# Kernel optimization log

Measured on AMD Instinct MI355X. Metric: run time of the kernel, lower is better.

Reference implementation:

```python
"""Hybrid bidirectional encoder layer (Hymba-style parallel head groups) applied to two request batches with shared weights.

Inputs : x_prompt (BATCH, SEQ, D_MODEL), x_sample (DEC_BATCH, DEC_SEQ, D_MODEL), plus all layer weights.
Outputs: (y_prompt (BATCH, SEQ, D_MODEL), y_sample (DEC_BATCH, DEC_SEQ, D_MODEL)).

Per layer: h = RMSNorm(x); one combined input projection whose columns are split into
  [S5 input u | MLA query latent | MLA kv latent | MLA shared rotary key];
  head group A: bidirectional S5 diagonal complex SSM (groups of 16 channels, 64-dim state each) + GLU;
  head group B: multi-head latent attention with decoupled rotary key, dense bidirectional;
  each group output RMS-normalised, concatenated, one output projection, residual add;
  then RMSNorm -> gated MLP with centred depthwise conv (width 3) -> residual add.
Final RMSNorm.
"""
import math
import jax
import jax.numpy as jnp
from jax import lax


D_MODEL = 4096
BATCH = 2
SEQ = 8192
DEPTH = 1
DEC_BATCH = 2
DEC_SEQ = 4096

MIX_WIDTH = D_MODEL
SSM_WIDTH = MIX_WIDTH // 2
SSM_GROUP = 16
SSM_GROUPS = SSM_WIDTH // SSM_GROUP
SSM_STATE = 64
ATTN_WIDTH = MIX_WIDTH - SSM_WIDTH
V_HEAD_DIM = 128
N_HEADS = ATTN_WIDTH // V_HEAD_DIM
QK_NOPE_DIM = 128
QK_ROPE_DIM = 64
Q_LORA_RANK = 896
KV_LORA_RANK = 512
IN_COLS = SSM_WIDTH + Q_LORA_RANK + KV_LORA_RANK + QK_ROPE_DIM
D_FF = 11008
CONV_WIDTH = 3
Q_BLOCK = 128
ROPE_THETA = 10000.0
EPS = 1e-6


def rms_norm(x, g):
    xf = x.astype(jnp.float32)
    xf = xf * lax.rsqrt(jnp.mean(xf * xf, axis=-1, keepdims=True) + EPS)
    return (xf * g.astype(jnp.float32)).astype(x.dtype)


def rope_tables(length):
    inv = 1.0 / (ROPE_THETA ** (jnp.arange(0, QK_ROPE_DIM, 2, dtype=jnp.float32) / QK_ROPE_DIM))
    ang = jnp.arange(length, dtype=jnp.float32)[:, None] * inv[None, :]
    return jnp.cos(ang)[:, None, :], jnp.sin(ang)[:, None, :]


def apply_rope(x, cos, sin):
    xf = x.astype(jnp.float32)
    half = QK_ROPE_DIM // 2
    x1, x2 = xf[..., :half], xf[..., half:]
    return jnp.concatenate([x1 * cos - x2 * sin, x2 * cos + x1 * sin], axis=-1).astype(x.dtype)


def _ssm_combine(earlier, later):
    a_i, b_i = earlier
    a_j, b_j = later
    return a_j * a_i, a_j * b_i + b_j


def s5_mixer(u, a_re, a_im, b_re, b_im, c_re, c_im, log_dt, d_skip, glu_w):
    bsz, length, _ = u.shape
    uf = u.astype(jnp.float32).reshape(bsz, length, SSM_GROUPS, SSM_GROUP)
    lam = lax.complex(a_re.astype(jnp.float32), a_im.astype(jnp.float32))
    dt = jnp.exp(log_dt.astype(jnp.float32))[..., None]
    abar = jnp.exp(lam * dt)
    bmat = lax.complex(b_re.astype(jnp.float32), b_im.astype(jnp.float32))
    bbar = ((abar - 1.0) / lam)[..., None] * bmat
    cmat = lax.complex(c_re.astype(jnp.float32), c_im.astype(jnp.float32))
    uc = uf.astype(jnp.complex64)
    y = d_skip.astype(jnp.float32) * uf
    for direction in range(2):
        bu = jnp.einsum('blgh,gph->blgp', uc, bbar[direction])
        a_el = jnp.broadcast_to(abar[direction], bu.shape)
        _, states = lax.associative_scan(_ssm_combine, (a_el, bu), reverse=(direction == 1), axis=1)
        y = y + jnp.real(jnp.einsum('blgp,ghp->blgh', states, cmat[direction]))
    y = y.reshape(bsz, length, SSM_WIDTH).astype(u.dtype)
    g = jax.nn.gelu(y)
    return g * jax.nn.sigmoid(g @ glu_w)


def mla_mixer(q_lat, kv_lat, k_rope_raw, q_norm_g, w_q_up, kv_norm_g, w_kv_up):
    bsz, length, _ = q_lat.shape
    q = (rms_norm(q_lat, q_norm_g) @ w_q_up).reshape(bsz, length, N_HEADS, QK_NOPE_DIM + QK_ROPE_DIM)
    kv = (rms_norm(kv_lat, kv_norm_g) @ w_kv_up).reshape(bsz, length, N_HEADS, QK_NOPE_DIM + V_HEAD_DIM)
    cos, sin = rope_tables(length)
    q_nope = q[..., :QK_NOPE_DIM]
    q_rope = apply_rope(q[..., QK_NOPE_DIM:], cos, sin)
    k_nope = kv[..., :QK_NOPE_DIM]
    v = kv[..., QK_NOPE_DIM:]
    k_rope = apply_rope(k_rope_raw[:, :, None, :], cos, sin)[:, :, 0, :]
    qb = min(Q_BLOCK, length)
    nb = length // qb
    qn_blocks = q_nope.reshape(bsz, nb, qb, N_HEADS, QK_NOPE_DIM).swapaxes(0, 1)
    qr_blocks = q_rope.reshape(bsz, nb, qb, N_HEADS, QK_ROPE_DIM).swapaxes(0, 1)
    scale = (QK_NOPE_DIM + QK_ROPE_DIM) ** -0.5

    def attend(blk):
        qn, qr = blk
        s = jnp.einsum('bqhd,bkhd->bhqk', qn, k_nope) + jnp.einsum('bqhr,bkr->bhqk', qr, k_rope)
        p = jax.nn.softmax(s.astype(jnp.float32) * scale, axis=-1).astype(v.dtype)
        return jnp.einsum('bhqk,bkhd->bqhd', p, v)

    out = lax.map(attend, (qn_blocks, qr_blocks))
    return out.swapaxes(0, 1).reshape(bsz, length, ATTN_WIDTH)


def conv_ffn(h, w_up, w_gate, conv_w, conv_b, w_down):
    up = h @ w_up
    pad = jnp.pad(up, ((0, 0), (1, 1), (0, 0)))
    up = pad[:, :-2] * conv_w[0] + pad[:, 1:-1] * conv_w[1] + pad[:, 2:] * conv_w[2] + conv_b
    return (jax.nn.silu(up) * (h @ w_gate)) @ w_down


def encode(x, w_in, norm_mix_g, ssm_a_re, ssm_a_im, ssm_b_re, ssm_b_im, ssm_c_re, ssm_c_im,
           ssm_log_dt, ssm_d, ssm_glu_w, q_norm_g, w_q_up, kv_norm_g, w_kv_up, ssm_out_norm_g,
           attn_out_norm_g, w_out, norm_ffn_g, w_ffn_up, w_ffn_gate, ffn_conv_w, ffn_conv_b,
           w_ffn_down, norm_final_g):
    o1 = SSM_WIDTH
    o2 = o1 + Q_LORA_RANK
    o3 = o2 + KV_LORA_RANK
    for l in range(DEPTH):
        h = rms_norm(x, norm_mix_g[l])
        proj = h @ w_in[l]
        ssm_out = s5_mixer(proj[..., :o1], ssm_a_re[l], ssm_a_im[l], ssm_b_re[l], ssm_b_im[l],
                           ssm_c_re[l], ssm_c_im[l], ssm_log_dt[l], ssm_d[l], ssm_glu_w[l])
        attn_out = mla_mixer(proj[..., o1:o2], proj[..., o2:o3], proj[..., o3:],
                             q_norm_g[l], w_q_up[l], kv_norm_g[l], w_kv_up[l])
        merged = jnp.concatenate([rms_norm(ssm_out, ssm_out_norm_g[l]),
                                  rms_norm(attn_out, attn_out_norm_g[l])], axis=-1)
        x = x + merged @ w_out[l]
        x = x + conv_ffn(rms_norm(x, norm_ffn_g[l]), w_ffn_up[l], w_ffn_gate[l],
                         ffn_conv_w[l], ffn_conv_b[l], w_ffn_down[l])
    return rms_norm(x, norm_final_g)


def setup_inputs(seed: int = 0) -> dict:
    key = jax.random.key(seed)
    ks = jax.random.split(key, 32)
    f32 = jnp.float32

    def nrm(k, shape, scale):
        return jax.random.normal(k, shape, f32) * scale

    def gain(k, shape):
        return 1.0 + 0.02 * jax.random.normal(k, shape, f32)

    a_re = -0.5 + 0.01 * jax.random.normal(ks[4], (DEPTH, 2, SSM_GROUPS, SSM_STATE), f32)
    a_im = math.pi * jnp.arange(SSM_STATE, dtype=f32) + 0.01 * jax.random.normal(ks[5], (DEPTH, 2, SSM_GROUPS, SSM_STATE), f32)
    log_dt = jax.random.uniform(ks[10], (DEPTH, 2, SSM_GROUPS), f32, math.log(0.001), math.log(0.1))
    return {
        'x_prompt': jax.random.normal(ks[0], (BATCH, SEQ, D_MODEL), f32),
        'x_sample': jax.random.normal(ks[1], (DEC_BATCH, DEC_SEQ, D_MODEL), f32),
        'w_in': nrm(ks[2], (DEPTH, D_MODEL, IN_COLS), D_MODEL ** -0.5),
        'norm_mix_g': gain(ks[3], (DEPTH, D_MODEL)),
        'ssm_a_re': a_re,
        'ssm_a_im': a_im,
        'ssm_b_re': nrm(ks[6], (DEPTH, 2, SSM_GROUPS, SSM_STATE, SSM_GROUP), (2 * SSM_GROUP) ** -0.5),
        'ssm_b_im': nrm(ks[7], (DEPTH, 2, SSM_GROUPS, SSM_STATE, SSM_GROUP), (2 * SSM_GROUP) ** -0.5),
        'ssm_c_re': nrm(ks[8], (DEPTH, 2, SSM_GROUPS, SSM_GROUP, SSM_STATE), (2 * SSM_STATE) ** -0.5),
        'ssm_c_im': nrm(ks[9], (DEPTH, 2, SSM_GROUPS, SSM_GROUP, SSM_STATE), (2 * SSM_STATE) ** -0.5),
        'ssm_log_dt': log_dt,
        'ssm_d': nrm(ks[11], (DEPTH, SSM_GROUPS, SSM_GROUP), 1.0),
        'ssm_glu_w': nrm(ks[12], (DEPTH, SSM_WIDTH, SSM_WIDTH), SSM_WIDTH ** -0.5),
        'q_norm_g': gain(ks[13], (DEPTH, Q_LORA_RANK)),
        'w_q_up': nrm(ks[14], (DEPTH, Q_LORA_RANK, N_HEADS * (QK_NOPE_DIM + QK_ROPE_DIM)), Q_LORA_RANK ** -0.5),
        'kv_norm_g': gain(ks[15], (DEPTH, KV_LORA_RANK)),
        'w_kv_up': nrm(ks[16], (DEPTH, KV_LORA_RANK, N_HEADS * (QK_NOPE_DIM + V_HEAD_DIM)), KV_LORA_RANK ** -0.5),
        'ssm_out_norm_g': gain(ks[17], (DEPTH, SSM_WIDTH)),
        'attn_out_norm_g': gain(ks[18], (DEPTH, ATTN_WIDTH)),
        'w_out': nrm(ks[19], (DEPTH, MIX_WIDTH, D_MODEL), MIX_WIDTH ** -0.5),
        'norm_ffn_g': gain(ks[20], (DEPTH, D_MODEL)),
        'w_ffn_up': nrm(ks[21], (DEPTH, D_MODEL, D_FF), D_MODEL ** -0.5),
        'w_ffn_gate': nrm(ks[22], (DEPTH, D_MODEL, D_FF), D_MODEL ** -0.5),
        'ffn_conv_w': nrm(ks[23], (DEPTH, CONV_WIDTH, D_FF), CONV_WIDTH ** -0.5),
        'ffn_conv_b': nrm(ks[24], (DEPTH, D_FF), 0.02),
        'w_ffn_down': nrm(ks[25], (DEPTH, D_FF, D_MODEL), D_FF ** -0.5),
        'norm_final_g': gain(ks[26], (D_MODEL,)),
    }


def reference(x_prompt, x_sample, w_in, norm_mix_g, ssm_a_re, ssm_a_im, ssm_b_re, ssm_b_im,
              ssm_c_re, ssm_c_im, ssm_log_dt, ssm_d, ssm_glu_w, q_norm_g, w_q_up, kv_norm_g,
              w_kv_up, ssm_out_norm_g, attn_out_norm_g, w_out, norm_ffn_g, w_ffn_up, w_ffn_gate,
              ffn_conv_w, ffn_conv_b, w_ffn_down, norm_final_g):
    y_prompt = encode(x_prompt, w_in, norm_mix_g, ssm_a_re, ssm_a_im, ssm_b_re, ssm_b_im, ssm_c_re,
                      ssm_c_im, ssm_log_dt, ssm_d, ssm_glu_w, q_norm_g, w_q_up, kv_norm_g, w_kv_up,
                      ssm_out_norm_g, attn_out_norm_g, w_out, norm_ffn_g, w_ffn_up, w_ffn_gate,
                      ffn_conv_w, ffn_conv_b, w_ffn_down, norm_final_g)
    y_sample = encode(x_sample, w_in, norm_mix_g, ssm_a_re, ssm_a_im, ssm_b_re, ssm_b_im, ssm_c_re,
                      ssm_c_im, ssm_log_dt, ssm_d, ssm_glu_w, q_norm_g, w_q_up, kv_norm_g, w_kv_up,
                      ssm_out_norm_g, attn_out_norm_g, w_out, norm_ffn_g, w_ffn_up, w_ffn_gate,
                      ffn_conv_w, ffn_conv_b, w_ffn_down, norm_final_g)
    return (y_prompt, y_sample)
```

## Files before the change

kernel.hip:

```cpp
#include <hip/hip_runtime.h>
#include <hip/hip_bf16.h>
#include <cstdio>
#include <cstdint>

namespace pg8 {
#define PG8_LAS __attribute__((address_space(3)))
typedef unsigned short bf16_t;
typedef short bf16x8 __attribute__((ext_vector_type(8)));
typedef float f32x4 __attribute__((ext_vector_type(4)));
typedef float f32x2 __attribute__((ext_vector_type(2)));
typedef unsigned u32x4 __attribute__((ext_vector_type(4)));
typedef unsigned u32x2 __attribute__((ext_vector_type(2)));
constexpr int BM = 256, BK = 64, HALF = 128, HTB = HALF * BK * 2  , STAGE_BYTES = 8 * HTB, NXCD = 8, WGM = 8;

__host__ __device__ __forceinline__ int lds_byte(int r, int c) { const int st = (r >> 4) * 2 + (c >> 5), rr = r & 15, cc = c & 31, ob = rr * 64 + cc * 2; return st * 1024 + (ob ^ (((ob >> 9) & 1) << 5)); }
__host__ __device__ __forceinline__ void stage_rc(int b, int& R, int& C) { const int st = b / 1024, sb = b % 1024, swz = sb ^ (((sb >> 9) & 1) << 5); R = (st >> 1) * 16 + swz / 64; C = (st & 1) * 32 + (swz % 64) / 2; }
__host__ __device__ __forceinline__ int perm32(int rho) { const int n = rho >> 4, i = rho & 15; return 8 * (i >> 2) + 4 * n + (i & 3); }

struct Unit { int pm, pn; };
struct Gemm { const bf16_t* A; const bf16_t* Bt; int lda, ldb, K; };

struct StaticOrder {
    int nM, nN, nwg, G, c;
    __host__ __device__ void init(int M, int N, int G_, int c_) { nM = M / BM; nN = N / BM; nwg = nM * nN; G = G_; c = c_; }
    __host__ __device__ bool next(int i, Unit& u) const {
        const long L = (long)i * G + c; if (L >= nwg) return false;
        int wgid = (int)L; { const int q = nwg / NXCD, r = nwg % NXCD, xcd = wgid % NXCD, off = wgid / NXCD; wgid = (xcd < r ? xcd * (q + 1) : r * (q + 1) + (xcd - r) * q) + off; }
        const int nig = WGM * nN, gid = wgid / nig, fm = gid * WGM, gsz = (nM - fm) < WGM ? (nM - fm) : WGM;
        u.pm = fm + ((wgid % nig) % gsz); u.pn = (wgid % nig) / gsz; return true;
    }
};
struct ZeroOrder { int n, G, c; __host__ __device__ bool next(int i, Unit& u) const { const long L = (long)i * G + c; if (L >= n) return false; u.pm = 0; u.pn = 0; return true; } };
struct RangeOrder { int base, n, nN; __host__ __device__ bool next(int i, Unit& u) const { if (i >= n) return false; const int L = base + i; u.pm = L / nN; u.pn = L % nN; return true; } };
struct GroupOrder {
    int n, per, G, c;
    __host__ __device__ bool next(int i, Unit& u) const { const long L = (long)i * G + c; if (L >= n) return false; u.pm = (int)L; u.pn = (int)L / per; return true; }
};

__device__ __forceinline__ unsigned cvt_pk_bf16(float lo, float hi) { unsigned r; asm volatile("v_cvt_pk_bf16_f32 %0, %1, %2" : "=v"(r) : "v"(lo), "v"(hi)); return r; }
__device__ __forceinline__ u32x4 pack8(const f32x4 a, const f32x4 b) { u32x4 w; w.x = cvt_pk_bf16(a[0], a[1]); w.y = cvt_pk_bf16(a[2], a[3]); w.z = cvt_pk_bf16(b[0], b[1]); w.w = cvt_pk_bf16(b[2], b[3]); return w; }

template <class Epi, class Sched>
__device__ __forceinline__ void gemm_phase(PG8_LAS unsigned char* lds, const Gemm g, const Sched& S, const Epi& E, int tid_in) {
    int tid_l = tid_in; asm volatile("" : "+v"(tid_l));
    const int tid = tid_l, wid = __builtin_amdgcn_readfirstlane(tid >> 6), lane = tid & 63, wr = wid >> 2, wc = wid & 3, fr = lane & 15, fq = lane >> 4;
    const int K = g.K, nt = K / BK;
    unsigned voffA[2], voffB[2];
#pragma unroll
    for (int i = 0; i < 2; ++i) { int R, C; stage_rc(tid * 16 + i * 8192, R, C); const int Rb = Epi::PERM ? ((R & ~31) + perm32(R & 31)) : R;
        voffA[i] = (unsigned)(R * g.lda + C) * 2u; voffB[i] = (unsigned)(Rb * g.ldb + C) * 2u; }
    asm volatile("" : "+v"(voffA[0]), "+v"(voffA[1]), "+v"(voffB[0]), "+v"(voffB[1]));
    const size_t kstep = (size_t)(BK * 2);
    const size_t hstepA = (size_t)HALF * g.lda * 2, hstepB = (size_t)HALF * g.ldb * 2;
    const size_t tstepA = 2 * hstepA, tstepB = 2 * hstepB;
    const unsigned ldsw = (unsigned)wid * 1024u;
    const int aoff = lds_byte(wr * 64 + fr, fq * 8), boff = lds_byte(wc * 32 + fr, fq * 8);
#define PG8_SA(b, h) (((b) * 2 + (h)) * HTB)
#define PG8_SB(b, h) ((4 + (b) * 2 + (h)) * HTB)
#define PG8_STAGE(bufoff, gbase, voff) do { _Pragma("unroll") for (int _i = 0; _i < 2; ++_i) \
        __builtin_amdgcn_global_load_lds((const unsigned*)((const char*)(gbase) + (voff)[_i]), (PG8_LAS unsigned*)(lds + (bufoff) + ldsw + _i * 8192), 16, 0, 0); } while (0)
#define PG8_LDA(dst, b, h) do { _Pragma("unroll") for (int m = 0; m < 4; ++m) _Pragma("unroll") for (int k = 0; k < 2; ++k) dst[m][k] = *(const PG8_LAS bf16x8*)(lds + PG8_SA(b, h) + aoff + m * 2048 + k * 1024); } while (0)
#define PG8_LDB(dst, b, h) do { _Pragma("unroll") for (int n = 0; n < 2; ++n) _Pragma("unroll") for (int k = 0; k < 2; ++k) dst[n][k] = *(const PG8_LAS bf16x8*)(lds + PG8_SB(b, h) + boff + n * 2048 + k * 1024); } while (0)
#define PG8_MMA(ai, bj, At, Bt) do { __builtin_amdgcn_s_setprio(1); _Pragma("unroll") for (int m = 0; m < 4; ++m) _Pragma("unroll") for (int n = 0; n < 2; ++n) _Pragma("unroll") for (int k = 0; k < 2; ++k) \
        acc[ai][bj][m][n] = __builtin_amdgcn_mfma_f32_16x16x32_bf16(Bt[n][k], At[m][k], acc[ai][bj][m][n], 0, 0, 0); __builtin_amdgcn_s_setprio(0); } while (0)
#define PG8_WAIT_V(n) asm volatile("s_waitcnt vmcnt(" #n ")" ::: "memory")
#define PG8_WAIT_L(n) asm volatile("s_waitcnt lgkmcnt(" #n ")" ::: "memory")
#define PG8_BAR __builtin_amdgcn_s_barrier()
#define PG8_SCHED __builtin_amdgcn_sched_barrier(0)
    Unit cur, nxt; int ui = 0;
    if (!S.next(0, cur)) return;
    f32x4 acc[2][2][4][2];
#pragma unroll
    for (int a = 0; a < 2; ++a)
#pragma unroll
        for (int b = 0; b < 2; ++b)
#pragma unroll
            for (int m = 0; m < 4; ++m)
#pragma unroll
                for (int n = 0; n < 2; ++n) acc[a][b][m][n] = (f32x4){0.f, 0.f, 0.f, 0.f};
    bf16x8 At[4][2], B0[2][2], B1[2][2];
    const char* cA = (const char*)g.A + (size_t)cur.pm * tstepA; const char* cB = (const char*)g.Bt + (size_t)cur.pn * tstepB;
    PG8_STAGE(PG8_SB(0, 0), cB, voffB); PG8_STAGE(PG8_SB(0, 1), cB + hstepB, voffB); PG8_STAGE(PG8_SA(0, 0), cA, voffA); PG8_STAGE(PG8_SA(0, 1), cA + hstepA, voffA);
    if (wr == 1) PG8_BAR;
    PG8_WAIT_V(2); PG8_BAR;
    PG8_STAGE(PG8_SB(1, 0), cB + kstep, voffB); PG8_STAGE(PG8_SA(1, 0), cA + kstep, voffA); PG8_STAGE(PG8_SB(1, 1), cB + hstepB + kstep, voffB);
    PG8_WAIT_V(6); PG8_BAR;
    for (;;) {
        const bool has_next = S.next(ui + 1, nxt);
        const char* nA = has_next ? (const char*)g.A + (size_t)nxt.pm * tstepA : cA; const char* nB = has_next ? (const char*)g.Bt + (size_t)nxt.pn * tstepB : cB;
#pragma unroll 1
        for (int t = 0; t < nt; t += 2) {
            const bool last = (t == nt - 2);
            if constexpr (Epi::MIDK) { if (t == (nt >> 1)) E.midk(acc, cur, wr, fr); }
            const char* a1 = cA + (size_t)(t + 1) * kstep;
            const char* a2 = last ? nA : cA + (size_t)(t + 2) * kstep; const char* b2 = last ? nB : cB + (size_t)(t + 2) * kstep;
            const char* a3 = a2 + kstep; const char* b3 = b2 + kstep;
            PG8_LDB(B0, 0, 0); PG8_LDB(B1, 0, 1); PG8_SCHED; PG8_LDA(At, 0, 0); PG8_STAGE(PG8_SA(1, 1), a1 + hstepA, voffA);
            PG8_WAIT_V(8); PG8_WAIT_L(0); PG8_BAR; PG8_MMA(0, 0, At, B0); PG8_MMA(0, 1, At, B1); PG8_BAR; PG8_SCHED;
            PG8_LDA(At, 0, 1); PG8_STAGE(PG8_SB(0, 0), b2, voffB); PG8_STAGE(PG8_SB(0, 1), b2 + hstepB, voffB); PG8_STAGE(PG8_SA(0, 0), a2, voffA);
            PG8_WAIT_V(8); PG8_WAIT_L(0); PG8_BAR; PG8_MMA(1, 0, At, B0); PG8_MMA(1, 1, At, B1); PG8_BAR; PG8_SCHED;
            PG8_LDB(B0, 1, 0); PG8_LDB(B1, 1, 1); PG8_SCHED; PG8_LDA(At, 1, 0); PG8_STAGE(PG8_SA(0, 1), a2 + hstepA, voffA);
            PG8_WAIT_V(8); PG8_WAIT_L(0); PG8_BAR; PG8_MMA(0, 0, At, B0); PG8_MMA(0, 1, At, B1); PG8_BAR; PG8_SCHED;
            PG8_LDA(At, 1, 1); PG8_STAGE(PG8_SB(1, 0), b3, voffB); PG8_STAGE(PG8_SB(1, 1), b3 + hstepB, voffB); PG8_STAGE(PG8_SA(1, 0), a3, voffA);
            PG8_WAIT_V(8); PG8_WAIT_L(0); PG8_BAR; PG8_MMA(1, 0, At, B0); PG8_MMA(1, 1, At, B1); PG8_BAR; PG8_SCHED;
        }
        if (wr == 0) PG8_BAR;
        E(acc, cur, wr, wc, fr, fq);
        if (!has_next) break;
#pragma unroll
        for (int a = 0; a < 2; ++a)
#pragma unroll
            for (int b = 0; b < 2; ++b)
#pragma unroll
                for (int m = 0; m < 4; ++m)
#pragma unroll
                    for (int n = 0; n < 2; ++n) acc[a][b][m][n] = (f32x4){0.f, 0.f, 0.f, 0.f};
        cur = nxt; cA = nA; cB = nB; ++ui;
        if (wr == 1) PG8_BAR;
    }
    PG8_WAIT_V(0);
    PG8_BAR;
#undef PG8_SA
#undef PG8_SB
#undef PG8_STAGE
#undef PG8_LDA
#undef PG8_LDB
#undef PG8_MMA
#undef PG8_WAIT_V
#undef PG8_WAIT_L
#undef PG8_BAR
#undef PG8_SCHED
}
}

constexpr int T = 24576, DM = 4096, DFF = 11008;
constexpr int NCHUNK = T / 16;
constexpr int QLAT = 896, KVLAT = 512, QW = 3072, KVW = 4096, MIXW = 2048;
constexpr float EPS = 1e-6f;
__device__ __forceinline__ int pos_of(int r) { return r < 16384 ? (r & 8191) : (r & 4095); }
__device__ __forceinline__ int len_of(int r) { return r < 16384 ? 8192 : 4096; }

typedef unsigned short bf16;
#define GAS __attribute__((address_space(1)))
#define LAS __attribute__((address_space(3)))
typedef unsigned v4u __attribute__((ext_vector_type(4)));
typedef unsigned v2u __attribute__((ext_vector_type(2)));
typedef float f32x4 __attribute__((ext_vector_type(4)));
typedef float f32x2 __attribute__((ext_vector_type(2)));
typedef short bf16x8 __attribute__((ext_vector_type(8)));

__device__ __forceinline__ unsigned f2bf(float f) { unsigned u = __builtin_bit_cast(unsigned, f); return (u + 0x7fffu + ((u >> 16) & 1u)) >> 16; }
__device__ __forceinline__ unsigned pk2(float lo, float hi) { return f2bf(lo) | (f2bf(hi) << 16); }
__device__ __forceinline__ float bf2f(unsigned short b) { return __builtin_bit_cast(float, (unsigned)b << 16); }
__device__ __forceinline__ float bflo(unsigned w) { return __builtin_bit_cast(float, w << 16); }
__device__ __forceinline__ float bfhi(unsigned w) { return __builtin_bit_cast(float, w & 0xffff0000u); }
__device__ __forceinline__ float sigmoidf_fast(float x) { return __builtin_amdgcn_rcpf(1.0f + __builtin_amdgcn_exp2f(-1.4426950408889634f * x)); }
__device__ __forceinline__ float gelu_tanh(float y) { const float in = 1.5957691216057308f * (y + 0.044715f * y * y * y); return y * sigmoidf_fast(in); }

namespace pg8 {
#define EPI_ROWS const int row0 = u.pm * 256 + wr * 64 + fr
__device__ __forceinline__ float sq8(const f32x4 a, const f32x4 b) { return (a[0] * a[0] + a[1] * a[1]) + (a[2] * a[2] + a[3] * a[3]) + (b[0] * b[0] + b[1] * b[1]) + (b[2] * b[2] + b[3] * b[3]); }
__device__ __forceinline__ float red_fq(float s) { s += __shfl_xor(s, 16); s += __shfl_xor(s, 32); return s; }

__device__ __forceinline__ f32x4 rope4(const f32x4 v, const f32x4 cs) { f32x4 o; o[0] = v[0] * cs[0] - v[1] * cs[1]; o[1] = v[1] * cs[0] + v[0] * cs[1]; o[2] = v[2] * cs[2] - v[3] * cs[3]; o[3] = v[3] * cs[2] + v[2] * cs[3]; return o; }

#define LAUNDER(p) asm volatile("" : "+v"(p))
struct EpiNull { static constexpr bool PERM = true, MIDK = false;
    __device__ __forceinline__ void midk(f32x4 (&)[2][2][4][2], const Unit&, int, int) const {}
    __device__ __forceinline__ void operator()(const f32x4 (&acc)[2][2][4][2], const Unit& u, int wr, int wc, int fr, int fq) const {
#pragma unroll
        for (int ai = 0; ai < 2; ++ai)
#pragma unroll
            for (int bj = 0; bj < 2; ++bj)
                asm volatile("" :: "v"(acc[ai][bj][0][0]), "v"(acc[ai][bj][0][1]), "v"(acc[ai][bj][1][0]), "v"(acc[ai][bj][1][1]), "v"(acc[ai][bj][2][0]), "v"(acc[ai][bj][2][1]), "v"(acc[ai][bj][3][0]), "v"(acc[ai][bj][3][1]));
    } };
struct EpiWin {
    static constexpr bool PERM = true, MIDK = false;
    const float* rstd_x; bf16_t* X; bf16_t* qlat; bf16_t* kvlat; bf16_t* krope; float* stQ; float* stKV; const float* ropetab;
    __device__ __forceinline__ void midk(f32x4 (&)[2][2][4][2], const Unit&, int, int) const {}
    __device__ __forceinline__ void operator()(const f32x4 (&acc)[2][2][4][2], const Unit& u, int wr, int wc, int fr, int fq) const {
        EPI_ROWS; const int tile = u.pn;
        const GAS float* rsp = (const GAS float*)(rstd_x + row0); LAUNDER(rsp);
        if (tile < 8) {
            const int c0 = tile * 256 + wc * 32 + 8 * fq;
            GAS bf16_t* xp0 = (GAS bf16_t*)X + ((size_t)((c0 >> 4) * NCHUNK + (row0 >> 4)) * 512 + 256 + (row0 & 15) * 16 + (c0 & 15)); LAUNDER(xp0);
#pragma unroll
            for (int ai = 0; ai < 2; ++ai)
#pragma unroll
                for (int m = 0; m < 4; ++m) { const float rs = rsp[ai * 128 + m * 16];
#pragma unroll
                    for (int bj = 0; bj < 2; ++bj)
                        *(GAS u32x4*)(xp0 + ((size_t)(bj * 8) * NCHUNK + ai * 8 + m) * 512) = pack8(acc[ai][bj][m][0] * rs, acc[ai][bj][m][1] * rs); }
        } else if (tile < 14) {
            const bool isq = tile < 12; const int tl = isq ? tile - 8 : tile - 12; const int ld = isq ? QLAT : KVLAT;
            const int c0 = tl * 256 + wc * 32 + 8 * fq;
            GAS bf16_t* op = (GAS bf16_t*)(isq ? qlat : kvlat) + (size_t)row0 * ld + c0; GAS float* sp = (GAS float*)(isq ? stQ + (size_t)row0 * 16 : stKV + (size_t)row0 * 8) + tl * 4 + wc; LAUNDER(op); LAUNDER(sp);
#pragma unroll
            for (int ai = 0; ai < 2; ++ai)
#pragma unroll
                for (int m = 0; m < 4; ++m) { const float rs = rsp[ai * 128 + m * 16]; float ss = 0.f;
#pragma unroll
                    for (int bj = 0; bj < 2; ++bj) { const f32x4 v0 = acc[ai][bj][m][0] * rs, v1 = acc[ai][bj][m][1] * rs; ss += sq8(v0, v1);
                        if (c0 + bj * 128 < ld) *(GAS u32x4*)(op + (size_t)(ai * 128 + m * 16) * ld + bj * 128) = pack8(v0, v1); }
                    ss = red_fq(ss); if (fq == 0) sp[(size_t)(ai * 128 + m * 16) * (isq ? 16 : 8)] = ss; }
        } else {
            if (wc < 2) { const int c = wc * 32 + 8 * fq;
                GAS bf16_t* op = (GAS bf16_t*)krope + (size_t)row0 * 64 + c; LAUNDER(op);
#pragma unroll
                for (int ai = 0; ai < 2; ++ai)
#pragma unroll
                    for (int m = 0; m < 4; ++m) { const int row = row0 + ai * 128 + m * 16; const float rs = rsp[ai * 128 + m * 16]; const int pos = pos_of(row);
                        const f32x4 cs0 = *(const GAS f32x4*)((const GAS float*)ropetab + (size_t)pos * 64 + c), cs1 = *(const GAS f32x4*)((const GAS float*)ropetab + (size_t)pos * 64 + c + 4);
                        const f32x4 v0 = rope4(acc[ai][0][m][0] * rs, cs0), v1 = rope4(acc[ai][0][m][1] * rs, cs1);
                        *(GAS u32x4*)(op + (size_t)(ai * 128 + m * 16) * 64) = pack8(v0, v1); } }
        }
    }
};
struct EpiSsm1 {
    static constexpr bool PERM = true, MIDK = false;
    bf16_t* X;
    __device__ __forceinline__ void midk(f32x4 (&)[2][2][4][2], const Unit&, int, int) const {}
    __device__ __forceinline__ void operator()(const f32x4 (&acc)[2][2][4][2], const Unit& u, int wr, int wc, int fr, int fq) const {
        EPI_ROWS; GAS bf16_t* op = (GAS bf16_t*)X + (size_t)row0 * 512 + wc * 32 + 8 * fq; LAUNDER(op);
#pragma unroll
        for (int ai = 0; ai < 2; ++ai)
#pragma unroll
            for (int m = 0; m < 4; ++m)
#pragma unroll
                for (int bj = 0; bj < 2; ++bj) *(GAS u32x4*)(op + (size_t)(ai * 128 + m * 16) * 512 + bj * 128) = pack8(acc[ai][bj][m][0], acc[ai][bj][m][1]);
    }
};
struct EpiSsm2 {
    static constexpr bool PERM = true, MIDK = false;
    bf16_t* gact;
    __device__ __forceinline__ void midk(f32x4 (&)[2][2][4][2], const Unit&, int, int) const {}
    __device__ __forceinline__ void operator()(const f32x4 (&acc)[2][2][4][2], const Unit& u, int wr, int wc, int fr, int fq) const {
        EPI_ROWS; const int g = u.pn; const int c0 = wc * 32 + 8 * fq;
        GAS bf16_t* op = (GAS bf16_t*)gact + ((size_t)(row0 - g * NCHUNK) * 16 + (c0 >> 4)) * MIXW + g * 16 + (c0 & 15); LAUNDER(op);
#pragma unroll
        for (int ai = 0; ai < 2; ++ai)
#pragma unroll
            for (int m = 0; m < 4; ++m)
#pragma unroll
                for (int bj = 0; bj < 2; ++bj) { f32x4 v0 = acc[ai][bj][m][0], v1 = acc[ai][bj][m][1];
#pragma unroll
                    for (int e = 0; e < 4; ++e) { v0[e] = gelu_tanh(v0[e]); v1[e] = gelu_tanh(v1[e]); }
                    *(GAS u32x4*)(op + ((size_t)(ai * 128 + m * 16) * 16 + bj * 8) * MIXW) = pack8(v0, v1); }
    }
};
struct EpiQ {
    static constexpr bool PERM = true, MIDK = false;
    const float* rstd_q; bf16_t* q; const float* ropetab;
    __device__ __forceinline__ void midk(f32x4 (&)[2][2][4][2], const Unit&, int, int) const {}
    __device__ __forceinline__ void operator()(const f32x4 (&acc)[2][2][4][2], const Unit& u, int wr, int wc, int fr, int fq) const {
        EPI_ROWS; const GAS float* rsp = (const GAS float*)(rstd_q + row0); GAS bf16_t* op = (GAS bf16_t*)q + (size_t)row0 * QW + u.pn * 256 + wc * 32 + 8 * fq; LAUNDER(rsp); LAUNDER(op);
#pragma unroll
        for (int ai = 0; ai < 2; ++ai)
#pragma unroll
            for (int m = 0; m < 4; ++m) { const int row = row0 + ai * 128 + m * 16; const float rs = rsp[ai * 128 + m * 16]; const int pos = pos_of(row);
#pragma unroll
                for (int bj = 0; bj < 2; ++bj) { const int strip = 8 * u.pn + 4 * bj + wc, s6 = strip % 6;
                    f32x4 v0 = acc[ai][bj][m][0] * rs, v1 = acc[ai][bj][m][1] * rs;
                    if (s6 >= 4) { const int pc = (s6 - 4) * 32 + 8 * fq;
                        const f32x4 cs0 = *(const GAS f32x4*)((const GAS float*)ropetab + (size_t)pos * 64 + pc), cs1 = *(const GAS f32x4*)((const GAS float*)ropetab + (size_t)pos * 64 + pc + 4);
                        v0 = rope4(v0, cs0); v1 = rope4(v1, cs1); }
                    *(GAS u32x4*)(op + (size_t)(ai * 128 + m * 16) * QW + bj * 128) = pack8(v0, v1); } }
    }
};
struct EpiKV {
    static constexpr bool PERM = true, MIDK = false;
    const float* rstd_kv; bf16_t* kv;
    __device__ __forceinline__ void midk(f32x4 (&)[2][2][4][2], const Unit&, int, int) const {}
    __device__ __forceinline__ void operator()(const f32x4 (&acc)[2][2][4][2], const Unit& u, int wr, int wc, int fr, int fq) const {
        EPI_ROWS; const GAS float* rsp = (const GAS float*)(rstd_kv + row0); GAS bf16_t* op = (GAS bf16_t*)kv + (size_t)row0 * KVW + u.pn * 256 + wc * 32 + 8 * fq; LAUNDER(rsp); LAUNDER(op);
#pragma unroll
        for (int ai = 0; ai < 2; ++ai)
#pragma unroll
            for (int m = 0; m < 4; ++m) { const float rs = rsp[ai * 128 + m * 16];
#pragma unroll
                for (int bj = 0; bj < 2; ++bj) *(GAS u32x4*)(op + (size_t)(ai * 128 + m * 16) * KVW + bj * 128) = pack8(acc[ai][bj][m][0] * rs, acc[ai][bj][m][1] * rs); }
    }
};
struct EpiGlu {
    static constexpr bool PERM = true, MIDK = false;
    const bf16_t* gact; bf16_t* merged; float* stA;
    __device__ __forceinline__ void midk(f32x4 (&)[2][2][4][2], const Unit&, int, int) const {}
    __device__ __forceinline__ void operator()(const f32x4 (&acc)[2][2][4][2], const Unit& u, int wr, int wc, int fr, int fq) const {
        EPI_ROWS; const int c0 = u.pn * 256 + wc * 32 + 8 * fq;
        const GAS bf16_t* gp = (const GAS bf16_t*)gact + (size_t)row0 * MIXW + c0; GAS bf16_t* op = (GAS bf16_t*)merged + (size_t)row0 * DM + c0; GAS float* sp = (GAS float*)stA + (size_t)row0 * 32 + u.pn * 4 + wc; LAUNDER(gp); LAUNDER(op); LAUNDER(sp);
#pragma unroll
        for (int ai = 0; ai < 2; ++ai)
#pragma unroll
            for (int m = 0; m < 4; ++m) { float ss = 0.f;
#pragma unroll
                for (int bj = 0; bj < 2; ++bj) {
                    const u32x4 gw = *(const GAS u32x4*)(gp + (size_t)(ai * 128 + m * 16) * MIXW + bj * 128);
                    f32x4 v0, v1; const f32x4 a0 = acc[ai][bj][m][0], a1 = acc[ai][bj][m][1];
                    v0[0] = bflo(gw.x) * sigmoidf_fast(a0[0]); v0[1] = bfhi(gw.x) * sigmoidf_fast(a0[1]); v0[2] = bflo(gw.y) * sigmoidf_fast(a0[2]); v0[3] = bfhi(gw.y) * sigmoidf_fast(a0[3]);
                    v1[0] = bflo(gw.z) * sigmoidf_fast(a1[0]); v1[1] = bfhi(gw.z) * sigmoidf_fast(a1[1]); v1[2] = bflo(gw.w) * sigmoidf_fast(a1[2]); v1[3] = bfhi(gw.w) * sigmoidf_fast(a1[3]);
                    ss += sq8(v0, v1);
                    *(GAS u32x4*)(op + (size_t)(ai * 128 + m * 16) * DM + bj * 128) = pack8(v0, v1); }
                ss = red_fq(ss); if (fq == 0) sp[(size_t)(ai * 128 + m * 16) * 32] = ss; }
    }
};
struct EpiWout {
    static constexpr bool PERM = true, MIDK = true;
    const float* xp; const float* xs; const float* r2; const float* ratio; bf16_t* x1b; float* stA;
    __device__ __forceinline__ void midk(f32x4 (&acc)[2][2][4][2], const Unit& u, int wr, int fr) const {
        EPI_ROWS; const GAS float* rp = (const GAS float*)(ratio + row0); LAUNDER(rp);
#pragma unroll
        for (int ai = 0; ai < 2; ++ai)
#pragma unroll
            for (int m = 0; m < 4; ++m) { const float rt = rp[ai * 128 + m * 16];
#pragma unroll
                for (int bj = 0; bj < 2; ++bj)
#pragma unroll
                    for (int n = 0; n < 2; ++n) acc[ai][bj][m][n] *= rt; }
    }
    __device__ __forceinline__ void operator()(const f32x4 (&acc)[2][2][4][2], const Unit& u, int wr, int wc, int fr, int fq) const {
        EPI_ROWS; const int c0 = u.pn * 256 + wc * 32 + 8 * fq; const int rowt = u.pm * 256;
        const GAS float* xin = (const GAS float*)(rowt < 16384 ? xp + (size_t)row0 * DM : xs + (size_t)(row0 - 16384) * DM) + c0;
        const GAS float* rsp = (const GAS float*)(r2 + row0); GAS bf16_t* bo = (GAS bf16_t*)x1b + (size_t)row0 * DM + c0; GAS float* sp = (GAS float*)stA + (size_t)row0 * 64 + u.pn * 4 + wc;
        LAUNDER(xin); LAUNDER(rsp); LAUNDER(bo); LAUNDER(sp);
#pragma unroll
        for (int ai = 0; ai < 2; ++ai)
#pragma unroll
            for (int m = 0; m < 4; ++m) { const float rs = rsp[ai * 128 + m * 16]; float ss = 0.f; const size_t ro = (size_t)(ai * 128 + m * 16) * DM;
#pragma unroll
                for (int bj = 0; bj < 2; ++bj) {
                    const f32x4 v0 = *(const GAS f32x4*)(xin + ro + bj * 128) + acc[ai][bj][m][0] * rs, v1 = *(const GAS f32x4*)(xin + ro + bj * 128 + 4) + acc[ai][bj][m][1] * rs;
                    ss += sq8(v0, v1);
                    *(GAS u32x4*)(bo + ro + bj * 128) = pack8(v0, v1); }
                ss = red_fq(ss); if (fq == 0) sp[(size_t)(ai * 128 + m * 16) * 64] = ss; }
    }
};
__device__ __forceinline__ float dpp_ror1(float v) { return __builtin_bit_cast(float, __builtin_amdgcn_update_dpp(0, __builtin_bit_cast(int, v), 0x121, 0xf, 0xf, false)); }
__device__ __forceinline__ float dpp_rol1(float v) { return __builtin_bit_cast(float, __builtin_amdgcn_update_dpp(0, __builtin_bit_cast(int, v), 0x12f, 0xf, 0xf, false)); }
struct EpiFfnA {
    static constexpr bool PERM = true, MIDK = false;
    const float* rstd; int row_base; bf16_t* act; bf16_t* halo_up; bf16_t* halo_gate; const float* cw; const float* cb;
    __device__ __forceinline__ void midk(f32x4 (&)[2][2][4][2], const Unit&, int, int) const {}
    __device__ __forceinline__ void operator()(const f32x4 (&acc)[2][2][4][2], const Unit& u, int wr, int wc, int fr, int fq) const {
        EPI_ROWS; const int f0 = u.pn * 128 + wc * 32 + 8 * fq;
        const GAS float* rsp = (const GAS float*)(rstd + row_base + row0); GAS bf16_t* actp = (GAS bf16_t*)act + (size_t)row0 * DFF + f0;
        const int strip0 = u.pm * 4 + wr;
        GAS bf16_t* hup_p = (GAS bf16_t*)halo_up + (size_t)strip0 * 4 * DFF + f0; GAS bf16_t* hg_p = (GAS bf16_t*)halo_gate + (size_t)strip0 * 2 * DFF + f0;
        const GAS float* cwp = (const GAS float*)(cw + f0); const GAS float* cbp = (const GAS float*)(cb + f0);
        asm volatile("" : "+v"(rsp), "+v"(actp), "+v"(hup_p), "+v"(hg_p), "+v"(cwp), "+v"(cbp));
#pragma unroll
        for (int ai = 0; ai < 2; ++ai) {
            float rs[4];
#pragma unroll
            for (int m = 0; m < 4; ++m) rs[m] = rsp[ai * 128 + m * 16];
#pragma unroll
            for (int n = 0; n < 2; ++n) {
                const f32x4 w0 = *(const GAS f32x4*)(cwp + 4 * n), w1 = *(const GAS f32x4*)(cwp + DFF + 4 * n), w2 = *(const GAS f32x4*)(cwp + 2 * DFF + 4 * n), wb = *(const GAS f32x4*)(cbp + 4 * n);
                f32x4 res[4], Uu[4];
#pragma unroll
                for (int e = 0; e < 4; ++e) {
                    float U[4], R[4], L[4];
#pragma unroll
                    for (int m = 0; m < 4; ++m) { U[m] = acc[ai][0][m][n][e] * rs[m]; R[m] = dpp_ror1(U[m]); L[m] = dpp_rol1(U[m]); Uu[m][e] = U[m]; }
#pragma unroll
                    for (int m = 0; m < 4; ++m) {
                        const float prev = (fr == 0) ? R[m > 0 ? m - 1 : 0] : R[m];
                        const float next = (fr == 15) ? L[m < 3 ? m + 1 : 3] : L[m];
                        const float cv = w0[e] * prev + w1[e] * U[m] + w2[e] * next + wb[e];
                        res[m][e] = cv * sigmoidf_fast(cv) * (acc[ai][1][m][n][e] * rs[m]);
                    }
                }
#pragma unroll
                for (int m = 0; m < 4; ++m) {
                    const bool edge = (m == 0 && fr == 0) || (m == 3 && fr == 15);
                    if (!edge) { u32x2 w; w.x = cvt_pk_bf16(res[m][0], res[m][1]); w.y = cvt_pk_bf16(res[m][2], res[m][3]); *(GAS u32x2*)(actp + (size_t)(ai * 128 + m * 16) * DFF + 4 * n) = w; }
                    if (m == 0 || m == 3) {
                        const int hs = (m == 0) ? (fr == 0 ? 0 : (fr == 1 ? 1 : -1)) : (fr == 14 ? 2 : (fr == 15 ? 3 : -1));
                        if (hs >= 0) { u32x2 w; w.x = cvt_pk_bf16(Uu[m][0], Uu[m][1]); w.y = cvt_pk_bf16(Uu[m][2], Uu[m][3]);
                            *(GAS u32x2*)(hup_p + ((size_t)(ai * 2) * 4 + hs) * DFF + 4 * n) = w;
                            if (hs == 0 || hs == 3) { const f32x4 gv = acc[ai][1][m][n] * rs[m]; u32x2 wg; wg.x = cvt_pk_bf16(gv[0], gv[1]); wg.y = cvt_pk_bf16(gv[2], gv[3]);
                                *(GAS u32x2*)(hg_p + ((size_t)(ai * 2) * 2 + (hs == 3 ? 1 : 0)) * DFF + 4 * n) = wg; } }
                    }
                }
            }
        }
    }
};
struct EpiDown {
    static constexpr bool PERM = true, MIDK = false;
    bf16_t* xb; int row_base; float* stA;
    __device__ __forceinline__ void midk(f32x4 (&)[2][2][4][2], const Unit&, int, int) const {}
    __device__ __forceinline__ void operator()(const f32x4 (&acc)[2][2][4][2], const Unit& u, int wr, int wc, int fr, int fq) const {
        EPI_ROWS; GAS bf16_t* xo = (GAS bf16_t*)xb + (size_t)(row_base + row0) * DM + u.pn * 256 + wc * 32 + 8 * fq; GAS float* sp = (GAS float*)stA + (size_t)(row_base + row0) * 64 + u.pn * 4 + wc; LAUNDER(xo); LAUNDER(sp);
#pragma unroll
        for (int ai = 0; ai < 2; ++ai)
#pragma unroll
            for (int m = 0; m < 4; ++m) { float ss = 0.f; const size_t ro = (size_t)(ai * 128 + m * 16) * DM;
#pragma unroll
                for (int bj = 0; bj < 2; ++bj) { GAS bf16_t* p = xo + ro + bj * 128; const u32x4 w = *(const GAS u32x4*)p; const f32x4 a0 = acc[ai][bj][m][0], a1 = acc[ai][bj][m][1];
                    f32x4 v0, v1; v0[0] = bflo(w.x) + a0[0]; v0[1] = bfhi(w.x) + a0[1]; v0[2] = bflo(w.y) + a0[2]; v0[3] = bfhi(w.y) + a0[3];
                    v1[0] = bflo(w.z) + a1[0]; v1[1] = bfhi(w.z) + a1[1]; v1[2] = bflo(w.w) + a1[2]; v1[3] = bfhi(w.w) + a1[3];
                    ss += sq8(v0, v1); *(GAS u32x4*)p = pack8(v0, v1); }
                ss = red_fq(ss); if (fq == 0) sp[(size_t)(ai * 128 + m * 16) * 64] = ss; }
    }
};
#undef EPI_ROWS
}

namespace attn {
using s16x4  = __attribute__((ext_vector_type(4))) short;
using f32x16 = __attribute__((ext_vector_type(16))) float;
using u32x4  = __attribute__((ext_vector_type(4))) unsigned;
constexpr int NW = 8, QBLK = 32, KVBLK = 64;
constexpr float SCALE = 0.07216878364870322f;
constexpr float THR = 8.f;
constexpr int LDQ = 3072, LDK = 4096, LDR = 64, LDO = 4096;
constexpr int SHM_V = KVBLK * 128 * 2, SHM_K = KVBLK * 128 * 2, SHM_R = KVBLK * 64 * 2;
constexpr int OFF_V = 0, OFF_K = 2 * SHM_V, OFF_R = OFF_K + 2 * SHM_K, OFF_WS = OFF_R + 2 * SHM_R, OFF_QR = OFF_WS + NW * 64 * 4, SHM_ATTN = OFF_QR + NW * 4096;
#define KSWZ(row, colB) ((row) * 256 + ((colB) ^ (((row) & 15) << 4)))
#define RSWZ(row, ch) ((row) * 128 + ((((ch) ^ (((row) >> 1) & 7))) << 4))
#define SBAR() __builtin_amdgcn_sched_barrier(0)
__device__ __forceinline__ void glds16(const void* gsrc, unsigned lds_dst) { unsigned keep;
  asm volatile("s_mov_b32 %0, m0\n\ts_mov_b32 m0, %2\n\ts_nop 0\n\tglobal_load_lds_dwordx4 %1, off\n\ts_mov_b32 m0, %0" : "=&s"(keep) : "v"(gsrc), "s"(lds_dst) : "memory"); }
__device__ __forceinline__ int crow(int r, int hi) { return (r & 3) + 8 * (r >> 2) + 4 * hi; }
__device__ __forceinline__ unsigned cvtpk(float lo, float hi) { unsigned r; asm volatile("v_cvt_pk_bf16_f32 %0, %1, %2" : "=v"(r) : "v"(lo), "v"(hi)); return r; }

__device__ __forceinline__ void partialSM(f32x16& p0, f32x16& p1, float& m_reg, float& mn, float& alpha) {
  constexpr float C = SCALE * 1.4426950408889634f;
  float pmax = p0[0];
#pragma unroll
  for (int r = 1; r < 16; ++r) pmax = fmaxf(pmax, p0[r]);
#pragma unroll
  for (int r = 0; r < 16; ++r) pmax = fmaxf(pmax, p1[r]);
  { auto rr = __builtin_amdgcn_permlane32_swap(__float_as_uint(pmax), __float_as_uint(pmax), false, false);
    pmax = fmaxf(__uint_as_float(rr[0]), __uint_as_float(rr[1])); }
  if (__builtin_expect(__all(pmax - m_reg <= THR / SCALE), 1)) { mn = m_reg; alpha = 1.f; }
  else { mn = fmaxf(m_reg, pmax); alpha = __builtin_amdgcn_exp2f((m_reg - mn) * C); m_reg = mn; }
  float mnC = -mn * C;
#pragma unroll
  for (int r = 0; r < 16; ++r) p0[r] = fmaf(p0[r], C, mnC);
#pragma unroll
  for (int r = 0; r < 16; ++r) p1[r] = fmaf(p1[r], C, mnC);
#pragma unroll
  for (int r = 0; r < 16; ++r) p0[r] = __builtin_amdgcn_exp2f(p0[r]);
}
__device__ __forceinline__ void finishSM(f32x16& p0, f32x16& p1, float alpha, float& l_reg, bf16x8& pa0, bf16x8& pa1, bf16x8& pa2, bf16x8& pa3) {
#pragma unroll
  for (int r = 0; r < 16; ++r) p1[r] = __builtin_amdgcn_exp2f(p1[r]);
  float ps = 0;
#pragma unroll
  for (int r = 0; r < 16; ++r) ps += p0[r];
#pragma unroll
  for (int r = 0; r < 16; ++r) ps += p1[r];
  { auto rr = __builtin_amdgcn_permlane32_swap(__float_as_uint(ps), __float_as_uint(ps), false, false);
    ps = __uint_as_float(rr[0]) + __uint_as_float(rr[1]); }
  l_reg = l_reg * alpha + ps;
#define PK4(P, BASE, OUT) do { unsigned a0 = cvtpk(P[BASE + 0], P[BASE + 1]), a1 = cvtpk(P[BASE + 2], P[BASE + 3]);   \
    unsigned b0 = cvtpk(P[BASE + 4], P[BASE + 5]), b1 = cvtpk(P[BASE + 6], P[BASE + 7]);                              \
    auto r0 = __builtin_amdgcn_permlane32_swap(a0, b0, false, false); auto r1 = __builtin_amdgcn_permlane32_swap(a1, b1, false, false); \
    u32x4 w = {r0[0], r1[0], r0[1], r1[1]}; OUT = *reinterpret_cast<bf16x8*>(&w); } while (0)
  PK4(p0, 0, pa0); PK4(p0, 8, pa1); PK4(p1, 0, pa2); PK4(p1, 8, pa3);
#undef PK4
}
__device__ __forceinline__ void qkt(f32x16& p0, f32x16& p1, const char* Ks, const char* Rs, const bf16x8* qr, const LAS char* qrl, int r32, int hi) {
  p0 = f32x16{}; p1 = f32x16{};
#pragma unroll
  for (int g4 = 0; g4 < 2; ++g4) {
#pragma unroll
    for (int dd = 0; dd < 4; ++dd) { const int d0 = g4 * 4 + dd; const int cb = (d0 * 16 + hi * 8) * 2;
      bf16x8 b0 = *reinterpret_cast<const bf16x8*>(Ks + KSWZ(r32, cb));
      bf16x8 b1 = *reinterpret_cast<const bf16x8*>(Ks + KSWZ(32 + r32, cb));
      p0 = __builtin_amdgcn_mfma_f32_32x32x16_bf16(b0, qr[d0], p0, 0, 0, 0);
      p1 = __builtin_amdgcn_mfma_f32_32x32x16_bf16(b1, qr[d0], p1, 0, 0, 0); }
    SBAR();
  }
#pragma unroll
  for (int d0 = 0; d0 < 4; ++d0) { const int ch = d0 * 2 + hi;
    bf16x8 b0 = *reinterpret_cast<const bf16x8*>(Rs + RSWZ(r32, ch));
    bf16x8 b1 = *reinterpret_cast<const bf16x8*>(Rs + RSWZ(32 + r32, ch));
    const bf16x8 qf = *(const LAS bf16x8*)(qrl + d0 * 1024);
    p0 = __builtin_amdgcn_mfma_f32_32x32x16_bf16(b0, qf, p0, 0, 0, 0);
    p1 = __builtin_amdgcn_mfma_f32_32x32x16_bf16(b1, qf, p1, 0, 0, 0); }
}
__device__ __forceinline__ int v_st(int k, int c) { const int kk = (k & ~0xC) | ((k & 4) << 1) | ((k & 8) >> 1); return ((kk >> 3) * 4 + (c >> 5)) * 512 + ((kk & 7) * 32 + (c & 31)) * 2; }
__device__ __forceinline__ int v_rd_base(int lane) { return ((lane & 3) << 3) | (((lane >> 2) & 3) << 6) | (((lane >> 4) & 1) << 5) | (((lane >> 5) & 1) << 8); }
constexpr int v_rd_off(int d0, int ks, int half) { return d0 * 512 + ks * 4096 + half * 2048; }
template <int OFF> __device__ __forceinline__ s16x4 tr_read(int vb) {
  s16x4 r; asm volatile("ds_read_b64_tr_b16 %0, %1 offset:%2" : "=&v"(r) : "v"(vb), "i"(OFF) : "memory"); return r;
}
template <int D0> __device__ __forceinline__ void pv_one(f32x16& od, int vb, bf16x8 pa0, bf16x8 pa1, bf16x8 pa2, bf16x8 pa3) {
  const s16x4 l0 = tr_read<v_rd_off(D0, 0, 0)>(vb), h0 = tr_read<v_rd_off(D0, 0, 1)>(vb), l1 = tr_read<v_rd_off(D0, 1, 0)>(vb), h1 = tr_read<v_rd_off(D0, 1, 1)>(vb);
  const s16x4 l2 = tr_read<v_rd_off(D0, 2, 0)>(vb), h2 = tr_read<v_rd_off(D0, 2, 1)>(vb), l3 = tr_read<v_rd_off(D0, 3, 0)>(vb), h3 = tr_read<v_rd_off(D0, 3, 1)>(vb);
  asm volatile("s_waitcnt lgkmcnt(0)" ::: "memory"); SBAR();
#define PK(L, H) (bf16x8){L[0], L[1], L[2], L[3], H[0], H[1], H[2], H[3]}
  od = __builtin_amdgcn_mfma_f32_32x32x16_bf16(pa0, PK(l0, h0), od, 0, 0, 0);
  od = __builtin_amdgcn_mfma_f32_32x32x16_bf16(pa1, PK(l1, h1), od, 0, 0, 0);
  od = __builtin_amdgcn_mfma_f32_32x32x16_bf16(pa2, PK(l2, h2), od, 0, 0, 0);
  od = __builtin_amdgcn_mfma_f32_32x32x16_bf16(pa3, PK(l3, h3), od, 0, 0, 0);
#undef PK
}
__device__ __forceinline__ void pv_d0(f32x16* o, int vb, bf16x8 pa0, bf16x8 pa1, bf16x8 pa2, bf16x8 pa3) {
  pv_one<0>(o[0], vb, pa0, pa1, pa2, pa3); pv_one<1>(o[1], vb, pa0, pa1, pa2, pa3); pv_one<2>(o[2], vb, pa0, pa1, pa2, pa3); pv_one<3>(o[3], vb, pa0, pa1, pa2, pa3);
}

typedef short v4i16_t __attribute__((ext_vector_type(4)));
__device__ __forceinline__ s16x4 vtr(const LAS char* p) { return __builtin_bit_cast(s16x4, __builtin_amdgcn_ds_read_tr16_b64_v4i16((LAS v4i16_t*)p)); }
#define PK4S(P, BASE, OUT) do { unsigned a0 = cvtpk(P[BASE + 0], P[BASE + 1]), a1 = cvtpk(P[BASE + 2], P[BASE + 3]);   \
    unsigned b0 = cvtpk(P[BASE + 4], P[BASE + 5]), b1 = cvtpk(P[BASE + 6], P[BASE + 7]);                              \
    auto r0 = __builtin_amdgcn_permlane32_swap(a0, b0, false, false); auto r1 = __builtin_amdgcn_permlane32_swap(a1, b1, false, false); \
    u32x4 w = {r0[0], r1[0], r0[1], r1[1]}; OUT = *reinterpret_cast<bf16x8*>(&w); } while (0)
__device__ __forceinline__ void attn_step(f32x16& c0, f32x16& c1, f32x16& q0, f32x16& q1, const LAS char* Kc, const LAS char* Rc, const LAS char* Vp,
                                          const bf16x8* qr, const LAS char* qrl, f32x16* o, float alp, float& l_reg, float& m_reg, float& mnc, float& alc, int ky, int rz, int hi) {
  constexpr float C = SCALE * 1.4426950408889634f;
  bf16x8 kf[2][2]; bf16x8 pa0, pa1, pa2, pa3; s16x4 vl[2][2], vh[2][2]; float ps = 0.f, pmax;
#define KLD(SET, D0) do { const int ca_ = ((D0) * 32) ^ ky; kf[SET][0] = *(const LAS bf16x8*)(Kc + ca_); kf[SET][1] = *(const LAS bf16x8*)(Kc + 8192 + ca_); } while (0)
#define RLD(SET, D) do { const int ca_ = ((((D) * 2 + hi) ^ rz) << 4); kf[SET][0] = *(const LAS bf16x8*)(Rc + ca_); kf[SET][1] = *(const LAS bf16x8*)(Rc + 4096 + ca_); } while (0)
#define VLD(SET, D0, KP) do { vl[SET][0] = vtr(Vp + (D0) * 512 + (2 * (KP)) * 4096); vh[SET][0] = vtr(Vp + (D0) * 512 + (2 * (KP)) * 4096 + 2048); \
    vl[SET][1] = vtr(Vp + (D0) * 512 + (2 * (KP) + 1) * 4096); vh[SET][1] = vtr(Vp + (D0) * 512 + (2 * (KP) + 1) * 4096 + 2048); } while (0)
#define QKM(SET, QF) do { c0 = __builtin_amdgcn_mfma_f32_32x32x16_bf16(kf[SET][0], QF, c0, 0, 0, 0); c1 = __builtin_amdgcn_mfma_f32_32x32x16_bf16(kf[SET][1], QF, c1, 0, 0, 0); } while (0)
#define VPK(SET, K) (bf16x8){vl[SET][K][0], vl[SET][K][1], vl[SET][K][2], vl[SET][K][3], vh[SET][K][0], vh[SET][K][1], vh[SET][K][2], vh[SET][K][3]}
#define PVM(SET, D0, PA, PB) do { o[D0] = __builtin_amdgcn_mfma_f32_32x32x16_bf16(PA, VPK(SET, 0), o[D0], 0, 0, 0); o[D0] = __builtin_amdgcn_mfma_f32_32x32x16_bf16(PB, VPK(SET, 1), o[D0], 0, 0, 0); } while (0)
#define PIN(x) asm volatile("" : "+v"(x))
#define EXPQ1(B) do { _Pragma("unroll") for (int r_ = (B); r_ < (B) + 4; ++r_) q1[r_] = __builtin_amdgcn_exp2f(q1[r_]); } while (0)
#define SUM8(P, B) do { _Pragma("unroll") for (int r_ = (B); r_ < (B) + 8; ++r_) ps += P[r_]; } while (0)
#define EXPC0(B) do { _Pragma("unroll") for (int r_ = (B); r_ < (B) + 4; ++r_) c0[r_] = __builtin_amdgcn_exp2f(c0[r_]); } while (0)
  KLD(0, 0); SBAR();
  KLD(1, 1); c0 = __builtin_amdgcn_mfma_f32_32x32x16_bf16(kf[0][0], qr[0], f32x16{}, 0, 0, 0); c1 = __builtin_amdgcn_mfma_f32_32x32x16_bf16(kf[0][1], qr[0], f32x16{}, 0, 0, 0); EXPQ1(0); PIN(q1); SBAR();
  KLD(0, 2); QKM(1, qr[1]); EXPQ1(4); PIN(q1); SBAR();
  KLD(1, 3); QKM(0, qr[2]); EXPQ1(8); PIN(q1); SBAR();
  KLD(0, 4); QKM(1, qr[3]); EXPQ1(12); PIN(q1); SBAR();
  KLD(1, 5); QKM(0, qr[4]); SUM8(q0, 0); PIN(ps); SBAR();
  KLD(0, 6); QKM(1, qr[5]); SUM8(q0, 8); PIN(ps); SBAR();
  KLD(1, 7); QKM(0, qr[6]); SUM8(q1, 0); PIN(ps); SBAR();
  RLD(0, 0); QKM(1, qr[7]); SUM8(q1, 8); PIN(ps); SBAR();
  { RLD(1, 1); const bf16x8 qf = *(const LAS bf16x8*)(qrl); QKM(0, qf);
    { auto rr = __builtin_amdgcn_permlane32_swap(__float_as_uint(ps), __float_as_uint(ps), false, false); ps = __uint_as_float(rr[0]) + __uint_as_float(rr[1]); }
    l_reg = l_reg * alp + ps; PK4S(q0, 0, pa0); PIN(pa0); PIN(l_reg); } SBAR();
  { RLD(0, 2); const bf16x8 qf = *(const LAS bf16x8*)(qrl + 1024); QKM(1, qf); PK4S(q0, 8, pa1); PIN(pa1); } SBAR();
  { RLD(1, 3); const bf16x8 qf = *(const LAS bf16x8*)(qrl + 2048); QKM(0, qf); PK4S(q1, 0, pa2); PIN(pa2); } SBAR();
  { VLD(0, 0, 0); const bf16x8 qf = *(const LAS bf16x8*)(qrl + 3072); QKM(1, qf); PK4S(q1, 8, pa3); PIN(pa3); } SBAR();
  VLD(1, 0, 1); PVM(0, 0, pa0, pa1);
  pmax = c0[0];
#pragma unroll
  for (int r = 1; r < 16; ++r) pmax = fmaxf(pmax, c0[r]);
  PIN(pmax); SBAR();
  VLD(0, 1, 0); PVM(1, 0, pa2, pa3);
#pragma unroll
  for (int r = 0; r < 16; ++r) pmax = fmaxf(pmax, c1[r]);
  PIN(pmax); SBAR();
  VLD(1, 1, 1); PVM(0, 1, pa0, pa1);
  { auto rr = __builtin_amdgcn_permlane32_swap(__float_as_uint(pmax), __float_as_uint(pmax), false, false); pmax = fmaxf(__uint_as_float(rr[0]), __uint_as_float(rr[1])); }
  if (__builtin_expect(__all(pmax - m_reg <= THR / SCALE), 1)) { mnc = m_reg; alc = 1.f; }
  else { mnc = fmaxf(m_reg, pmax); alc = __builtin_amdgcn_exp2f((m_reg - mnc) * C); m_reg = mnc; }
  const float mnC = -mnc * C;
#pragma unroll
  for (int r = 0; r < 16; ++r) c0[r] = fmaf(c0[r], C, mnC);
  PIN(c0); SBAR();
  VLD(0, 2, 0); PVM(1, 1, pa2, pa3);
#pragma unroll
  for (int r = 0; r < 16; ++r) c1[r] = fmaf(c1[r], C, mnC);
  PIN(c1); SBAR();
  VLD(1, 2, 1); PVM(0, 2, pa0, pa1); EXPC0(0); PIN(c0); SBAR();
  VLD(0, 3, 0); PVM(1, 2, pa2, pa3); EXPC0(4); PIN(c0); SBAR();
  VLD(1, 3, 1); PVM(0, 3, pa0, pa1); EXPC0(8); PIN(c0); SBAR();
  PVM(1, 3, pa2, pa3); EXPC0(12); PIN(c0); SBAR();
#undef KLD
#undef RLD
#undef VLD
#undef QKM
#undef VPK
#undef PVM
#undef EXPQ1
#undef PIN
#undef SUM8
#undef EXPC0
}

__device__ __forceinline__ void attn_unit(const bf16* __restrict__ Qb, const bf16* __restrict__ Kh, const bf16* __restrict__ Vh, const bf16* __restrict__ Rh,
                                          bf16* __restrict__ Ob, float* __restrict__ st, int seq, char* lds, int tid_in) {
  const int wid = tid_in;
  int lane_l = (int)__builtin_amdgcn_mbcnt_hi(~0u, __builtin_amdgcn_mbcnt_lo(~0u, 0u)); asm volatile("" : "+v"(lane_l));
  const int lane = lane_l, tid = wid * 64 + lane, r32 = lane & 31, hi = lane >> 5; (void)tid;
  char* V_lds = lds + OFF_V; char* K_lds = lds + OFF_K; char* R_lds = lds + OFF_R;
  float* ws = (float*)(lds + OFF_WS) + wid * 64; float* li_l = ws; float* al_l = ws + 32;
  float m_reg = -1e30f, l_reg = 0; f32x16 o[4] = {}; bf16x8 qr[8];
  const bf16* Qw = Qb + (long)(wid * QBLK + r32) * LDQ + hi * 8;
#pragma unroll
  for (int d0 = 0; d0 < 8; ++d0) qr[d0] = *(const GAS bf16x8*)(Qw + d0 * 16);
  LAS char* qrl = (LAS char*)(lds + OFF_QR + wid * 4096 + lane * 16);
#pragma unroll
  for (int d0 = 0; d0 < 4; ++d0) *(LAS bf16x8*)(qrl + d0 * 1024) = *(const GAS bf16x8*)(Qw + (8 + d0) * 16);
  unsigned kof0, kof1, rof, vof0, vof1;
  { const int q0 = wid, q1 = wid + 8;
    { const int row = 4 * q0 + (lane >> 4), ch = (lane & 15) ^ (row & 15); kof0 = (unsigned)(row * LDK + ch * 8) * 2u; }
    { const int row = 4 * q1 + (lane >> 4), ch = (lane & 15) ^ (row & 15); kof1 = (unsigned)(row * LDK + ch * 8) * 2u; }
    { const int row = 8 * q0 + (lane >> 3), ch = (lane & 7) ^ ((row >> 1) & 7); rof = (unsigned)(row * LDR + ch * 8) * 2u; }
    { const int st = 2 * q0 + (lane >> 5), gi = lane & 31, kk = (st >> 2) * 8 + (gi >> 2), c = (st & 3) * 32 + (gi & 3) * 8, k = (kk & ~0xC) | ((kk & 4) << 1) | ((kk & 8) >> 1); vof0 = (unsigned)(k * LDK + c) * 2u; }
    { const int st = 2 * q1 + (lane >> 5), gi = lane & 31, kk = (st >> 2) * 8 + (gi >> 2), c = (st & 3) * 32 + (gi & 3) * 8, k = (kk & ~0xC) | ((kk & 4) << 1) | ((kk & 8) >> 1); vof1 = (unsigned)(k * LDK + c) * 2u; } }
  const unsigned lds0 = (unsigned)(uintptr_t)lds;
  const unsigned dK = (unsigned)__builtin_amdgcn_readfirstlane(lds0 + OFF_K + wid * 1024), dR = (unsigned)__builtin_amdgcn_readfirstlane(lds0 + OFF_R + wid * 1024), dV = (unsigned)__builtin_amdgcn_readfirstlane(lds0 + OFF_V + wid * 1024);
#define DMA_KR(t, st) do { const char* kb_ = (const char*)Kh + (size_t)(t) * (KVBLK * LDK * 2); const char* rb_ = (const char*)Rh + (size_t)(t) * (KVBLK * LDR * 2); \
    glds16(kb_ + kof0, dK + (st) * SHM_K); glds16(kb_ + kof1, dK + (st) * SHM_K + 8192); glds16(rb_ + rof, dR + (st) * SHM_R); } while (0)
#define DMA_V(t, st) do { const char* vb_ = (const char*)Vh + (size_t)(t) * (KVBLK * LDK * 2); glds16(vb_ + vof0, dV + (st) * SHM_V); glds16(vb_ + vof1, dV + (st) * SHM_V + 8192); } while (0)
#define WAIT_BAR() asm volatile("s_waitcnt vmcnt(0) lgkmcnt(0)\n\ts_barrier" ::: "memory")
  const int vb0 = (int)(uintptr_t)V_lds + v_rd_base(lane);
#define RESC(a) do { if (__any((a) < 1.f)) { if (hi == 0) al_l[r32] = (a); asm volatile("s_waitcnt lgkmcnt(0)" ::: "memory"); \
    _Pragma("unroll") for (int d = 0; d < 4; ++d) _Pragma("unroll") for (int r = 0; r < 16; ++r) o[d][r] *= al_l[crow(r, hi)]; } } while (0)
  f32x16 pA0, pA1, pB0, pB1; float mnA, mnB, alA, alB; bf16x8 pa0, pa1, pa2, pa3; const int NT = seq / KVBLK;
  DMA_KR(0, 0); DMA_V(0, 0); WAIT_BAR();
  DMA_KR(1, 1);
  qkt(pA0, pA1, K_lds, R_lds, qr, qrl, r32, hi); partialSM(pA0, pA1, m_reg, mnA, alA);
  WAIT_BAR();
  const LAS char* Kc0 = (const LAS char*)K_lds + r32 * 256; const LAS char* Rc0 = (const LAS char*)R_lds + r32 * 128; const LAS char* Vp0 = (const LAS char*)V_lds + v_rd_base(lane);
  const int ky = (hi * 16) ^ ((r32 & 15) << 4), rz = (r32 >> 1) & 7;
#pragma unroll 1
  for (int j = 1; j + 1 < NT; j += 2) {
    DMA_KR(j + 1, 0); DMA_V(j, 1);
    attn_step(pB0, pB1, pA0, pA1, Kc0 + SHM_K, Rc0 + SHM_R, Vp0, qr, qrl, o, alA, l_reg, m_reg, mnB, alB, ky, rz, hi);
    RESC(alB); WAIT_BAR();
    if (j + 2 < NT) DMA_KR(j + 2, 1);
    DMA_V(j + 1, 0);
    attn_step(pA0, pA1, pB0, pB1, Kc0, Rc0, Vp0 + SHM_V, qr, qrl, o, alB, l_reg, m_reg, mnA, alA, ky, rz, hi);
    RESC(alA); WAIT_BAR();
  }
  DMA_V(NT - 1, 1);
  SBAR(); qkt(pB0, pB1, K_lds + SHM_K, R_lds + SHM_R, qr, qrl, r32, hi);
  finishSM(pA0, pA1, alA, l_reg, pa0, pa1, pa2, pa3); SBAR();
  pv_d0(o, vb0, pa0, pa1, pa2, pa3); partialSM(pB0, pB1, m_reg, mnB, alB);
  RESC(alB); WAIT_BAR();
  finishSM(pB0, pB1, alB, l_reg, pa0, pa1, pa2, pa3); SBAR();
  pv_d0(o, vb0 + SHM_V, pa0, pa1, pa2, pa3);
  if (hi == 0) li_l[r32] = l_reg; asm volatile("s_waitcnt lgkmcnt(0)" ::: "memory");
  int lane_e = (int)__builtin_amdgcn_mbcnt_hi(~0u, __builtin_amdgcn_mbcnt_lo(~0u, 0u)); asm volatile("" : "+v"(lane_e)); const int r32e = lane_e & 31, hie = lane_e >> 5;
  GAS bf16* Ow = (GAS bf16*)Ob + (long)(wid * QBLK + 4 * hie) * LDO + r32e; GAS float* stw = (GAS float*)st + (long)(wid * QBLK + 4 * hie) * 16;
  asm volatile("" : "+v"(Ow), "+v"(stw));
#pragma unroll
  for (int r = 0; r < 16; ++r) { const int ro = (r & 3) + 8 * (r >> 2); const float rl = __builtin_amdgcn_rcpf(li_l[ro + 4 * hie]); float ss = 0.f;
#pragma unroll
    for (int d0 = 0; d0 < 4; ++d0) { const float v = o[d0][r] * rl; ss += v * v; Ow[(long)ro * LDO + d0 * 32] = (bf16)f2bf(v); }
    ss += __shfl_xor(ss, 1); ss += __shfl_xor(ss, 2); ss += __shfl_xor(ss, 4); ss += __shfl_xor(ss, 8); ss += __shfl_xor(ss, 16);
    if (r32e == 0) stw[ro * 16] = ss; }
#undef DMA_KR
#undef DMA_V
#undef WAIT_BAR
#undef RESC
}
#undef KSWZ
#undef RSWZ
#undef SBAR
}

constexpr size_t MiB = 1u << 20;
constexpr size_t WS_CTL = 0, CTL_ZERO_BYTES = 1 * MiB;
constexpr size_t WS_RSTDX = 1 * MiB, WS_RSTDQ = WS_RSTDX + 98304, WS_RSTDKV = WS_RSTDQ + 98304, WS_R2 = WS_RSTDKV + 98304, WS_RATIO = WS_R2 + 98304, WS_RSTDX1 = WS_RATIO + 98304;
constexpr size_t WS_STA = 2 * MiB;
constexpr size_t WS_STB = 8 * MiB;
constexpr size_t WS_STQ = 10 * MiB;
constexpr size_t WS_STKV = 12 * MiB;
constexpr size_t WS_ROPE = 13 * MiB;
constexpr size_t WS_WIN = 16 * MiB;
constexpr size_t WS_WGLU = 46 * MiB;
constexpr size_t WS_WQ = 54 * MiB;
constexpr size_t WS_WKV = 60 * MiB;
constexpr size_t WS_WOUT = 64 * MiB;
constexpr size_t WS_WUG = 96 * MiB;
constexpr size_t WS_WDN = 268 * MiB;
constexpr size_t WS_W1T = 354 * MiB;
constexpr size_t WS_W2T = 370 * MiB;
constexpr size_t WS_A = 402 * MiB;
constexpr size_t WS_B = 594 * MiB;
constexpr size_t WS_QLAT = 786 * MiB, WS_KVLAT = 828 * MiB, WS_KROPE = 852 * MiB;
constexpr size_t WS_GACT = 856 * MiB;
constexpr size_t WS_HUP = 952 * MiB, WS_HGATE = 964 * MiB, WS_END = 970 * MiB;
static_assert(WS_HUP + (size_t)128 * 4 * DFF * 2 <= WS_HGATE && WS_HGATE + (size_t)128 * 2 * DFF * 2 <= WS_END, "halo");
constexpr size_t OUT_X = 0, OUT_KV = 192 * MiB;
constexpr int CW_BAR = 4096;

constexpr int NWAVES = 8;
constexpr int RING_BYTES = 131072, LDSCTL_OFF = RING_BYTES, MISC_OFF = LDSCTL_OFF + 320, LDS_BYTES = 147456;

typedef GAS unsigned gu32;
#define RLX_AGENT __ATOMIC_RELAXED, __HIP_MEMORY_SCOPE_AGENT
#define LDS_WAIT() asm volatile("s_waitcnt lgkmcnt(0)" ::: "memory")

#define XB_TMO      128
#define XB_XCNT(j)  (256  + 64 * (j))
#define XB_XSUB(j)  (1280 + 64 * (j))
#define XB_XGEN(j)  (2304 + 64 * (j))
#define XB_TOP      3328
#define XB_TOPGEN   3392
#define XCD_BAR_WORDS 3456
#define XB_SPIN_CAP (1u << 18)
__device__ __forceinline__ unsigned xb_ld(unsigned* p)              { return __hip_atomic_load(p, __ATOMIC_RELAXED, __HIP_MEMORY_SCOPE_AGENT); }
__device__ __forceinline__ unsigned xb_add(unsigned* p, unsigned v) { return __hip_atomic_fetch_add(p, v, __ATOMIC_RELAXED, __HIP_MEMORY_SCOPE_AGENT); }
__device__ __forceinline__ unsigned xb_xcc_id() { return (unsigned)__builtin_amdgcn_s_getreg((3 << 11) | 20) & 0xFu; }
#define XB_SPIN(cond, bar) do { unsigned _sp = 0; while (cond) { __builtin_amdgcn_s_sleep(1); \
    if ((++_sp & 255u) == 0u) { if (xb_ld(&(bar)[XB_TMO])) break; if (_sp > XB_SPIN_CAP) { atomicAdd(&(bar)[XB_TMO], 1u); break; } } } } while (0)
struct XcdBarrier { unsigned* bar; unsigned x; volatile LAS unsigned* st; };
__device__ __forceinline__ XcdBarrier xcd_barrier_post(unsigned* bar, volatile LAS unsigned* st) {
    XcdBarrier b; b.bar = bar; b.x = xb_xcc_id(); b.st = st;
    if (threadIdx.x == 0) (void)xb_add(&bar[XB_XCNT(b.x)], 1u);
    return b;
}
__device__ __forceinline__ void xcd_barrier_complete(unsigned* bar, unsigned x, unsigned& nloc, unsigned& nx) {
    const unsigned G = gridDim.x * gridDim.y * gridDim.z;
    unsigned sum, cnt, mine, sp = 0u;
    for (;;) {
        sum = 0u; cnt = 0u; mine = 0u;
#pragma unroll
        for (unsigned j = 0; j < 16; ++j) { const unsigned c = xb_ld(&bar[XB_XCNT(j)]); sum += c; cnt += (c > 0u) ? 1u : 0u; mine = (j == x) ? c : mine; }
        if (sum == G) break;
        __builtin_amdgcn_s_sleep(1);
        if ((++sp & 255u) == 0u) { if (xb_ld(&bar[XB_TMO])) break; if (sp > XB_SPIN_CAP) { atomicAdd(&bar[XB_TMO], 1u); break; } }
    }
    nloc = mine > 0u ? mine : 1u; nx = cnt > 0u ? cnt : 1u;
}
__device__ __forceinline__ void xcd_barrier(const XcdBarrier& b) {
    asm volatile("s_waitcnt vmcnt(0)" ::: "memory");
    __syncthreads();
    if (threadIdx.x == 0) {
        unsigned* bar = b.bar;
        __builtin_amdgcn_s_waitcnt(0);
        unsigned nloc = b.st[0], nx = b.st[1];
        if (nloc == 0u) { xcd_barrier_complete(bar, b.x, nloc, nx); b.st[0] = nloc; b.st[1] = nx; }
        const unsigned old = xb_add(&bar[XB_XSUB(b.x)], 1u);
        const unsigned gen = old / nloc;
        if (old + 1u == (gen + 1u) * nloc) {
            __builtin_amdgcn_fence(__ATOMIC_RELEASE, "agent");
            asm volatile("s_waitcnt vmcnt(0)" ::: "memory");
            const unsigned og = xb_add(&bar[XB_TOP], 1u);
            const unsigned tg = og / nx;
            if (og + 1u == (tg + 1u) * nx) xb_add(&bar[XB_TOPGEN], 1u);
            else XB_SPIN(xb_ld(&bar[XB_TOPGEN]) == tg, bar);
            __builtin_amdgcn_fence(__ATOMIC_ACQUIRE, "agent");
            xb_add(&bar[XB_XGEN(b.x)], 1u);
            asm volatile("s_waitcnt vmcnt(0)" ::: "memory");
        } else {
            XB_SPIN(xb_ld(&bar[XB_XGEN(b.x)]) == gen, bar);
            __builtin_amdgcn_fence(__ATOMIC_ACQUIRE, "agent");
            asm volatile("s_waitcnt vmcnt(0)" ::: "memory");
        }
    }
    __syncthreads();
}

__device__ __forceinline__ float wave_sum(float v) {
#pragma unroll
    for (int o = 1; o < 64; o <<= 1) v += __shfl_xor(v, o);
    return v;
}
template <class RowMap>
__device__ __forceinline__ void transpose_item(const float* W, int K, int N, bf16* WT, const float* g1, const float* g2, int ksplit, RowMap rm, LAS float* scr, int item, int lane) {
    const int nblk = N / 64; int kb, nb;
    if ((nblk & 3) == 0) { const int w = item & 7, rest = item >> 3, q = nblk >> 2; nb = (rest % q) * 4 + (w & 3); kb = (rest / q) * 2 + (w >> 2); }
    else { kb = item / nblk; nb = item % nblk; }
    const int k0 = 64 * kb, n0 = 64 * nb;
    f32x2 wv[32];
    const GAS f32x2* wp = (const GAS f32x2*)((const GAS float*)W + (size_t)(k0 + (lane >> 5)) * N + n0) + (lane & 31);
#pragma unroll
    for (int i = 0; i < 32; ++i) wv[i] = *(const GAS f32x2*)((const GAS float*)wp + (size_t)(2 * i) * N);
    float gn[32];
#pragma unroll
    for (int i = 0; i < 32; ++i) { const int k = k0 + 2 * i + (lane >> 5); gn[i] = g1 ? (k < ksplit ? g1[k] : g2[k - ksplit]) : 1.0f; }
    const int c = lane & 7;
#pragma unroll
    for (int sub = 0; sub < 2; ++sub) {
#pragma unroll
        for (int i = 0; i < 32; ++i) { const int kk = 2 * i + (lane >> 5); scr[kk * 33 + (lane & 31)] = (sub ? wv[i].y : wv[i].x) * gn[i]; }
        LDS_WAIT(); asm volatile("" ::: "memory");
#pragma unroll
        for (int j = 0; j < 4; ++j) { const int nl = (lane >> 3) + 8 * j; const LAS float* s = scr + (8 * c) * 33 + nl;
            v4u o; o.x = pg8::cvt_pk_bf16(s[0 * 33], s[1 * 33]); o.y = pg8::cvt_pk_bf16(s[2 * 33], s[3 * 33]); o.z = pg8::cvt_pk_bf16(s[4 * 33], s[5 * 33]); o.w = pg8::cvt_pk_bf16(s[6 * 33], s[7 * 33]);
            *(GAS v4u*)(WT + (size_t)rm(n0 + 2 * nl + sub) * K + k0 + 8 * c) = o; }
        LDS_WAIT(); asm volatile("" ::: "memory");
    }
}
struct RmId  { __device__ __forceinline__ int operator()(int n) const { return n; } };
struct RmWin { __device__ __forceinline__ int operator()(int n) const { if (n < 2944) return n; if (n < 3456) return n + 128; const int i = n - 3456; return 3584 + (i < 32 ? 2 * i : 2 * (i - 32) + 1); } };
struct RmQ   { __device__ __forceinline__ int operator()(int n) const { const int r = n % 192, hb = n - r; if (r < 128) return n; const int i = r - 128; return hb + 128 + (i < 32 ? 2 * i : 2 * (i - 32) + 1); } };
struct RmUp  { __device__ __forceinline__ int operator()(int n) const { return (n >> 7) * 256 + (n & 127); } };
struct RmGate{ __device__ __forceinline__ int operator()(int n) const { return (n >> 7) * 256 + 128 + (n & 127); } };

__device__ __forceinline__ void sincos_d(double a, double& s, double& c) {
    const double kd = __builtin_rint(a * 0.63661977236758134308); const long k = (long)kd;
    double r = __builtin_fma(-kd, 1.57079632679489655800e+00, a); r = __builtin_fma(-kd, 6.12323399573676603587e-17, r);
    const double r2 = r * r;
    double sp = 1.0 / 6227020800.0; sp = sp * r2 - 1.0 / 39916800.0; sp = sp * r2 + 1.0 / 362880.0; sp = sp * r2 - 1.0 / 5040.0; sp = sp * r2 + 1.0 / 120.0; sp = sp * r2 - 1.0 / 6.0; sp = sp * r2 * r + r;
    double cp = 1.0 / 479001600.0; cp = cp * r2 - 1.0 / 3628800.0; cp = cp * r2 + 1.0 / 40320.0; cp = cp * r2 - 1.0 / 720.0; cp = cp * r2 + 1.0 / 24.0; cp = cp * r2 - 0.5; cp = cp * r2 + 1.0;
    const int q = (int)(k & 3);
    s = (q == 0) ? sp : (q == 1) ? cp : (q == 2) ? -sp : -cp;
    c = (q == 0) ? cp : (q == 1) ? -sp : (q == 2) ? -cp : sp;
}

__device__ __forceinline__ void ssm_weights_group(int g, const float* a_re, const float* a_im, const float* b_re, const float* b_im, const float* c_re, const float* c_im,
                                                  const float* log_dt, const float* dskip, bf16* W1t, bf16* W2t, LAS float* L, int tid) {
    LAS float* PW = L;
    LAS float* BB = PW + 2 * 17 * 64 * 2;
    LAS float* CC = BB + 2 * 64 * 16 * 2;
    LAS float* KT = CC + 2 * 16 * 64 * 2;
    for (int i = tid; i < 2 * 17 * 64; i += 512) { const int d = i / (17 * 64), e = (i / 64) % 17, p = i & 63;
        const double dt = exp((double)log_dt[d * 128 + g]); const double are = a_re[(d * 128 + g) * 64 + p], aim = a_im[(d * 128 + g) * 64 + p];
        const double mag = exp((double)e * dt * are); double s, c; sincos_d((double)e * dt * aim, s, c);
        PW[i * 2] = (float)(mag * c); PW[i * 2 + 1] = (float)(mag * s); }
    for (int i = tid; i < 2 * 64 * 16; i += 512) { const int d = i / 1024, p = (i >> 4) & 63, h = i & 15;
        const double dt = exp((double)log_dt[d * 128 + g]); const double are = a_re[(d * 128 + g) * 64 + p], aim = a_im[(d * 128 + g) * 64 + p];
        const double x = dt * are, y = dt * aim; double sy, cy, sh, ch; sincos_d(y, sy, cy); sincos_d(0.5 * y, sh, ch);
        const double em1 = expm1(x); const double re1 = em1 * cy - 2.0 * sh * sh, im1 = (em1 + 1.0) * sy;
        const double den = are * are + aim * aim; const double qre = (re1 * are + im1 * aim) / den, qim = (im1 * are - re1 * aim) / den;
        const size_t bi = ((size_t)((d * 128 + g) * 64 + p)) * 16 + h; const double br = b_re[bi], bim = b_im[bi];
        BB[i * 2] = (float)(qre * br - qim * bim); BB[i * 2 + 1] = (float)(qre * bim + qim * br); }
    for (int i = tid; i < 2 * 16 * 64; i += 512) { const int d = i / 1024, h = (i >> 6) & 15, p = i & 63; const size_t ci = ((size_t)((d * 128 + g) * 16 + h)) * 64 + p;
        CC[i * 2] = c_re[ci]; CC[i * 2 + 1] = c_im[ci]; }
    __syncthreads();
    { const int d = tid >> 8, e = (tid >> 4) & 15, h = tid & 15; float acc[16];
#pragma unroll
        for (int q = 0; q < 16; ++q) acc[q] = 0.f;
        for (int p = 0; p < 64; ++p) { const float cr = CC[((d * 16 + h) * 64 + p) * 2], ci = CC[((d * 16 + h) * 64 + p) * 2 + 1];
            const float pr = PW[((d * 17 + e) * 64 + p) * 2], pi = PW[((d * 17 + e) * 64 + p) * 2 + 1];
            const float tr = cr * pr - ci * pi, ti = cr * pi + ci * pr; const LAS f32x4* bp = (const LAS f32x4*)(BB + ((d * 64 + p) * 16) * 2);
#pragma unroll
            for (int q = 0; q < 8; ++q) { const f32x4 b = bp[q]; acc[2 * q] += tr * b[0] - ti * b[1]; acc[2 * q + 1] += tr * b[2] - ti * b[3]; } }
#pragma unroll
        for (int q = 0; q < 16; ++q) KT[((d * 16 + e) * 16 + h) * 16 + q] = acc[q]; }
    __syncthreads();
    for (int i = tid; i < 256 * 32; i += 512) { const int n = i >> 5, k0 = (i & 31) * 8; const int d = n >> 7, im = (n >> 6) & 1, p = n & 63; const int s = k0 >> 4, h0 = k0 & 15, e = d ? s : 15 - s;
        const float pr = PW[((d * 17 + e) * 64 + p) * 2], pi = PW[((d * 17 + e) * 64 + p) * 2 + 1]; float v[8];
#pragma unroll
        for (int j = 0; j < 8; ++j) { const float br = BB[((d * 64 + p) * 16 + h0 + j) * 2], bi = BB[((d * 64 + p) * 16 + h0 + j) * 2 + 1]; v[j] = im ? (pr * bi + pi * br) : (pr * br - pi * bi); }
        v4u o; o.x = pk2(v[0], v[1]); o.y = pk2(v[2], v[3]); o.z = pk2(v[4], v[5]); o.w = pk2(v[6], v[7]);
        *(GAS v4u*)(W1t + ((size_t)(g * 256 + n)) * 256 + k0) = o; }
    for (int i = tid; i < 256 * 64; i += 512) { const int n = i >> 6, k0 = (i & 63) * 8; const int j = n >> 4, h = n & 15; float v[8];
        if (k0 < 256) { const int d = k0 >> 7, im = (k0 >> 6) & 1, p0 = k0 & 63, e = d ? 16 - j : j + 1;
#pragma unroll
            for (int q = 0; q < 8; ++q) { const int p = p0 + q; const float cr = CC[((d * 16 + h) * 64 + p) * 2], ci = CC[((d * 16 + h) * 64 + p) * 2 + 1];
                const float pr = PW[((d * 17 + e) * 64 + p) * 2], pi = PW[((d * 17 + e) * 64 + p) * 2 + 1]; v[q] = im ? -(cr * pi + ci * pr) : (cr * pr - ci * pi); }
        } else { const int s = (k0 - 256) >> 4, h0 = (k0 - 256) & 15;
#pragma unroll
            for (int q = 0; q < 8; ++q) { const int hh = h0 + q; float val = 0.f;
                if (s <= j) val += KT[((0 * 16 + (j - s)) * 16 + h) * 16 + hh];
                if (s >= j) val += KT[((1 * 16 + (s - j)) * 16 + h) * 16 + hh];
                if (s == j && h == hh) val += dskip[g * 16 + h];
                v[q] = val; } }
        v4u o; o.x = pk2(v[0], v[1]); o.y = pk2(v[2], v[3]); o.z = pk2(v[4], v[5]); o.w = pk2(v[6], v[7]);
        *(GAS v4u*)(W2t + ((size_t)(g * 256 + n)) * 512 + k0) = o; }
    __syncthreads();
}
#ifndef PROBE_ATTN
#define PROBE_ATTN 1
#endif
#ifndef PROBE_P0
#define PROBE_P0 1
#endif
#ifndef PROBE_P1
#define PROBE_P1 1
#endif
#ifndef PROBE_P7
#define PROBE_P7 1
#endif
#ifndef PROBE_FA
#define PROBE_FA 1
#endif

struct Args { const float* in[27]; float* out; unsigned char* ws; int ph_lo, ph_hi; };

__global__ void __launch_bounds__(NWAVES * 64, 2) enc_fwd(Args args) {
    extern __shared__ __attribute__((aligned(16))) unsigned char lds[];
    LAS unsigned char* ldsb = (LAS unsigned char*)lds;
    volatile LAS unsigned* MISC = (volatile LAS unsigned*)(ldsb + MISC_OFF);
    const int wave0 = __builtin_amdgcn_readfirstlane(threadIdx.x >> 6);
    const int G = gridDim.x, bx = blockIdx.x; const int vcu = (G % 8 == 0) ? (bx % 8) * (G / 8) + bx / 8 : bx;
    const int NGW = G * NWAVES, NGT = G * NWAVES * 64;
    gu32* ctl = (gu32*)(args.ws + WS_CTL);
#define PHB unsigned char* wsl = args.ws; unsigned char* outl = (unsigned char*)args.out; asm volatile("" : "+s"(wsl), "+s"(outl)); \
    int tid = wave0 * 64 + (int)__builtin_amdgcn_mbcnt_hi(~0u, __builtin_amdgcn_mbcnt_lo(~0u, 0u)); asm volatile("" : "+v"(tid)); const int lane = tid & 63, wave = wave0; \
    const int gw = vcu * NWAVES + wave, gt = vcu * (NWAVES * 64) + tid; (void)lane; (void)gw; (void)gt; (void)wsl; (void)outl
#define x_p (args.in[0])
#define x_s (args.in[1])
#define rstd_x ((float*)(wsl + WS_RSTDX))
#define rstd_q ((float*)(wsl + WS_RSTDQ))
#define rstd_kv ((float*)(wsl + WS_RSTDKV))
#define r2v ((float*)(wsl + WS_R2))
#define ratio ((float*)(wsl + WS_RATIO))
#define rstd_x1 ((float*)(wsl + WS_RSTDX1))
#define stA ((float*)(wsl + WS_STA))
#define stB ((float*)(wsl + WS_STB))
#define stQ ((float*)(wsl + WS_STQ))
#define stKV ((float*)(wsl + WS_STKV))
#define ropetab ((float*)(wsl + WS_ROPE))
#define Wi ((bf16*)(wsl + WS_WIN))
#define Wglu ((bf16*)(wsl + WS_WGLU))
#define Wq ((bf16*)(wsl + WS_WQ))
#define Wkv ((bf16*)(wsl + WS_WKV))
#define Wout ((bf16*)(wsl + WS_WOUT))
#define Wug ((bf16*)(wsl + WS_WUG))
#define Wdn ((bf16*)(wsl + WS_WDN))
#define W1t ((bf16*)(wsl + WS_W1T))
#define W2t ((bf16*)(wsl + WS_W2T))
#define bufA ((bf16*)(wsl + WS_A))
#define bufB ((bf16*)(wsl + WS_B))
#define qlat ((bf16*)(wsl + WS_QLAT))
#define kvlat ((bf16*)(wsl + WS_KVLAT))
#define krope ((bf16*)(wsl + WS_KROPE))
#define gact ((bf16*)(wsl + WS_GACT))
#define hup ((bf16*)(wsl + WS_HUP))
#define hgate ((bf16*)(wsl + WS_HGATE))
#define X ((bf16*)(outl + OUT_X))
#define kvb ((bf16*)(outl + OUT_KV))
#define xoutf ((float*)outl)
    for (int u = threadIdx.x; u < (LDS_BYTES - LDSCTL_OFF) / 4; u += NWAVES * 64) ((LAS unsigned*)(ldsb + LDSCTL_OFF))[u] = 0u;
    __syncthreads();
    XcdBarrier bar = xcd_barrier_post((unsigned*)(ctl + CW_BAR), MISC + 8);
    const int lo = args.ph_lo, hi = args.ph_hi;
#ifndef PHMASK
#define PHMASK 0xfffffffu
#endif
#define IN(k) (((PHMASK >> ((k) < 9 ? (k) : ((k) >= 18 ? 12 : 9 + ((k) - 9) % 3))) & 1u) && lo <= (k) && (k) < hi)
#define SEAM(k) do { if (IN(k) && IN((k) + 1)) xcd_barrier(bar); } while (0)

#pragma unroll 1
    for (int rep = 0; rep < PROBE_P0; ++rep)
    if (IN(0)) {
        PHB;
        if (rep) __syncthreads();
        if (vcu < 128) ssm_weights_group(vcu, args.in[4], args.in[5], args.in[6], args.in[7], args.in[8], args.in[9], args.in[10], args.in[11], W1t, W2t, (LAS float*)ldsb, tid);
        LAS float* scr = (LAS float*)(ldsb + wave * 16384);
        constexpr int I_IN = 64 * 55, I_GLU = 32 * 32, I_Q = 14 * 48, I_KV = 8 * 64, I_OUT = 64 * 64, I_UP = 64 * 172, I_DN = 172 * 64;
        constexpr int NITEMS = I_IN + I_GLU + I_Q + I_KV + I_OUT + 2 * I_UP + I_DN;
#ifndef PROBE_TR
#define PROBE_TR 1
#endif
#ifndef PROBE_X
#define PROBE_X 1
#endif
        for (int it2 = gw; it2 < PROBE_TR * NITEMS; it2 += NGW) { const int it = it2 % NITEMS;
            int r = it;
            if (r < I_IN) { transpose_item(args.in[2], 4096, 3520, Wi, args.in[3], args.in[3], 4096, RmWin(), scr, r, lane); continue; } r -= I_IN;
            if (r < I_GLU) { transpose_item(args.in[12], 2048, 2048, Wglu, nullptr, nullptr, 0, RmId(), scr, r, lane); continue; } r -= I_GLU;
            if (r < I_Q) { transpose_item(args.in[14], 896, 3072, Wq, args.in[13], args.in[13], 896, RmQ(), scr, r, lane); continue; } r -= I_Q;
            if (r < I_KV) { transpose_item(args.in[16], 512, 4096, Wkv, args.in[15], args.in[15], 512, RmId(), scr, r, lane); continue; } r -= I_KV;
            if (r < I_OUT) { transpose_item(args.in[19], 4096, 4096, Wout, args.in[17], args.in[18], 2048, RmId(), scr, r, lane); continue; } r -= I_OUT;
            if (r < I_UP) { transpose_item(args.in[21], 4096, 11008, Wug, args.in[20], args.in[20], 4096, RmUp(), scr, r, lane); continue; } r -= I_UP;
            if (r < I_UP) { transpose_item(args.in[22], 4096, 11008, Wug, args.in[20], args.in[20], 4096, RmGate(), scr, r, lane); continue; } r -= I_UP;
            transpose_item(args.in[25], 11008, 4096, Wdn, nullptr, nullptr, 0, RmId(), scr, r, lane);
        }
        for (int i = gt; i < 320 * 512; i += NGT) { const int rr = i >> 9, c8 = (i & 511) * 8; const int row = rr < 128 ? 2944 + rr : 3648 + (rr - 128);
            *(GAS v4u*)(Wi + (size_t)row * 4096 + c8) = (v4u){0u, 0u, 0u, 0u}; }
        for (int m2 = gw; m2 < PROBE_X * T; m2 += NGW) { const int m = m2 % T; const float* xr = m < 16384 ? x_p + (size_t)m * DM : x_s + (size_t)(m - 16384) * DM;
            f32x4 v[16]; float s = 0.f;
#pragma unroll
            for (int j = 0; j < 16; ++j) { v[j] = *((const GAS f32x4*)xr + lane + 64 * j); s += (v[j].x * v[j].x + v[j].y * v[j].y) + (v[j].z * v[j].z + v[j].w * v[j].w); }
            s = wave_sum(s); if (lane == 0) rstd_x[m] = 1.0f / sqrtf(s * (1.0f / DM) + EPS);
            GAS v2u* o8 = (GAS v2u*)(bufA + (size_t)m * DM) + lane;
#pragma unroll
            for (int j = 0; j < 16; ++j) o8[64 * j] = (v2u){pg8::cvt_pk_bf16(v[j].x, v[j].y), pg8::cvt_pk_bf16(v[j].z, v[j].w)}; }
        for (int i = gt; i < 8192 * 32; i += NGT) { const int pos = i >> 5, k = i & 31; const double inv = exp(-(double)k * (9.210340371976184 / 32.0));
            double s, c; sincos_d((double)pos * inv, s, c); *(GAS f32x2*)(ropetab + (size_t)i * 2) = (f32x2){(float)c, (float)s}; }
    }
    SEAM(0);

#pragma unroll 1
    for (int rep = 0; rep < PROBE_P1; ++rep)
    if (IN(1)) {
        PHB;
        pg8::Gemm g{bufA, Wi, DM, DM, DM}; pg8::StaticOrder S; S.init(T, 3840, G, bx);
        pg8::EpiWin E{rstd_x, X, qlat, kvlat, krope, stQ, stKV, ropetab};
        pg8::gemm_phase(ldsb, g, S, E, tid);
    }
    SEAM(1);

    if (IN(2)) {
        PHB;
        pg8::Gemm g{X + 256, W1t, 512, 256, 256}; pg8::GroupOrder S{768, 6, G, bx};
        pg8::EpiSsm1 E{X};
        pg8::gemm_phase(ldsb, g, S, E, tid);
        for (int r = gt; r < T; r += NGT) { float s = 0.f;
#pragma unroll
            for (int j = 0; j < 4; ++j) { const f32x4 v = *(const GAS f32x4*)(stQ + (size_t)r * 16 + 4 * j); s += (v.x + v.y) + (v.z + v.w); }
            rstd_q[r] = 1.0f / sqrtf(s * (1.0f / QLAT) + EPS); float s2 = 0.f;
#pragma unroll
            for (int j = 0; j < 2; ++j) { const f32x4 v = *(const GAS f32x4*)(stKV + (size_t)r * 8 + 4 * j); s2 += (v.x + v.y) + (v.z + v.w); }
            rstd_kv[r] = 1.0f / sqrtf(s2 * (1.0f / KVLAT) + EPS); }
    }
    SEAM(2);

    if (IN(3)) {
        PHB;
        const bool scan_cu = (G == 256) ? ((vcu & 1) == 0) : true;
        if (G == 256 ? scan_cu : (wave < 4)) { const int task = (G == 256) ? (vcu >> 1) * 8 + wave : vcu * 4 + wave;
            if (task < 1024) { const int seq = task >> 8, g = (task >> 1) & 127, dir = task & 1, p = lane;
                const int c0 = seq < 2 ? seq * 512 : 1024 + (seq - 2) * 256, nc = seq < 2 ? 512 : 256;
                const double dt = exp((double)args.in[10][dir * 128 + g]); const double are = args.in[4][(dir * 128 + g) * 64 + p], aim = args.in[5][(dir * 128 + g) * 64 + p];
                const double mag = exp(16.0 * dt * are); double sn, cs; sincos_d(16.0 * dt * aim, sn, cs);
                const float ar = (float)(mag * cs), ai = (float)(mag * sn);
                GAS bf16* Xg = (GAS bf16*)X + (size_t)g * NCHUNK * 512 + dir * 128 + p;
                float zr = 0.f, zi = 0.f;
                for (int cb = 0; cb < nc; cb += 16) {
                    unsigned short sre[16], sim[16];
#pragma unroll
                    for (int i = 0; i < 16; ++i) { const int c = dir ? (c0 + nc - 1 - (cb + i)) : (c0 + cb + i); sre[i] = Xg[(size_t)c * 512]; sim[i] = Xg[(size_t)c * 512 + 64]; }
#pragma unroll
                    for (int i = 0; i < 16; ++i) { const int c = dir ? (c0 + nc - 1 - (cb + i)) : (c0 + cb + i);
                        Xg[(size_t)c * 512] = (bf16)f2bf(zr); Xg[(size_t)c * 512 + 64] = (bf16)f2bf(zi);
                        const float sr = bf2f(sre[i]), si = bf2f(sim[i]); const float nr = ar * zr - ai * zi + sr, ni = ar * zi + ai * zr + si; zr = nr; zi = ni; }
                }
            }
        }
        __syncthreads();
        if (G == 256) { pg8::Gemm g{qlat, Wq, QLAT, QLAT, QLAT}; pg8::RangeOrder S{scan_cu ? (vcu >> 1) * 3 : 384 + (vcu >> 1) * 6, scan_cu ? 3 : 6, 12}; pg8::EpiQ E{rstd_q, bufA, ropetab}; pg8::gemm_phase(ldsb, g, S, E, tid); }
        else { pg8::Gemm g{qlat, Wq, QLAT, QLAT, QLAT}; pg8::StaticOrder S; S.init(T, QW, G, bx); pg8::EpiQ E{rstd_q, bufA, ropetab}; pg8::gemm_phase(ldsb, g, S, E, tid); }
        { pg8::Gemm g{kvlat, Wkv, KVLAT, KVLAT, KVLAT}; pg8::StaticOrder S; S.init(T, KVW, G, bx); pg8::EpiKV E{rstd_kv, kvb}; pg8::gemm_phase(ldsb, g, S, E, tid); }
    }
    SEAM(3);

    if (IN(4)) {
        PHB;
        pg8::Gemm g{X, W2t, 512, 512, 512}; pg8::GroupOrder S{768, 6, G, bx};
        pg8::EpiSsm2 E{gact};
        pg8::gemm_phase(ldsb, g, S, E, tid);
    }
    SEAM(4);

    if (IN(5)) {
        PHB;
#ifndef NO_GLU
        { pg8::Gemm g{gact, Wglu, MIXW, MIXW, MIXW}; pg8::StaticOrder S; S.init(T, MIXW, G, bx); pg8::EpiGlu E{gact, bufB, stA}; pg8::gemm_phase(ldsb, g, S, E, tid); }
#endif
#ifndef NO_ATTN
        const int xcd = vcu >> 5, cc = vcu & 31; const int nun = (G == 256) ? 6 : (1536 - bx + G - 1) / G;
#pragma unroll 1
        for (int i2 = 0; i2 < PROBE_ATTN * nun; ++i2) { const int i = i2 % nun;
            int bh, qb, seq, rowbase;
            if (G == 256) { if (i < 4) { bh = xcd * 4 + i; qb = cc; seq = 8192; } else { bh = xcd * 4 + 2 * (i - 4) + (cc >> 4); qb = cc & 15; seq = 4096; } }
            else { const int uidx = bx + i * G; if (uidx < 1024) { bh = uidx >> 5; qb = uidx & 31; seq = 8192; } else { const int v = uidx - 1024; bh = v >> 4; qb = v & 15; seq = 4096; } }
            const int b = bh >> 4, h = bh & 15; rowbase = (seq == 8192) ? b * 8192 : 16384 + b * 4096;
            __syncthreads();
            attn::attn_unit(bufA + (size_t)(rowbase + qb * 256) * QW + h * 192, kvb + (size_t)rowbase * KVW + h * 256, kvb + (size_t)rowbase * KVW + h * 256 + 128,
                            krope + (size_t)rowbase * 64, bufB + (size_t)(rowbase + qb * 256) * DM + 2048 + h * 128, stB + (size_t)(rowbase + qb * 256) * 16 + h, seq, (char*)lds, wave0);
        }
#endif
    }
    SEAM(5);

    if (IN(6)) {
        PHB;
        for (int r = gt; r < T; r += NGT) { float s = 0.f;
#pragma unroll
            for (int j = 0; j < 8; ++j) { const f32x4 v = *(const GAS f32x4*)(stA + (size_t)r * 32 + 4 * j); s += (v.x + v.y) + (v.z + v.w); }
            const float r1 = 1.0f / sqrtf(s * (1.0f / MIXW) + EPS); float s2 = 0.f;
#pragma unroll
            for (int j = 0; j < 4; ++j) { const f32x4 v = *(const GAS f32x4*)(stB + (size_t)r * 16 + 4 * j); s2 += (v.x + v.y) + (v.z + v.w); }
            const float r2 = 1.0f / sqrtf(s2 * (1.0f / MIXW) + EPS); r2v[r] = r2; ratio[r] = r1 / r2; }
    }
    SEAM(6);

#pragma unroll 1
    for (int rep = 0; rep < PROBE_P7; ++rep)
    if (IN(7)) {
        PHB;
        pg8::Gemm g{bufB, Wout, DM, DM, DM}; pg8::StaticOrder S; S.init(T, DM, G, bx);
        pg8::EpiWout E{x_p, x_s, r2v, ratio, bufA, stA};
        pg8::gemm_phase(ldsb, g, S, E, tid);
    }
    SEAM(7);

    if (IN(8)) {
        PHB;
        for (int r = gt; r < T; r += NGT) { float s = 0.f;
#pragma unroll
            for (int j = 0; j < 16; ++j) { const f32x4 v = *(const GAS f32x4*)(stA + (size_t)r * 64 + 4 * j); s += (v.x + v.y) + (v.z + v.w); }
            rstd_x1[r] = 1.0f / sqrtf(s * (1.0f / DM) + EPS); }
    }
    SEAM(8);

#ifdef PROBE_KLOOP
    if (IN(9)) {
        PHB;
#pragma unroll 1
        for (int ch = 0; ch < 3; ++ch) { pg8::Gemm g{bufA + (size_t)(ch * 8192) * DM, Wug, DM, DM, DM}; pg8::StaticOrder S; S.init(8192, 2 * DFF, G, bx); pg8::EpiNull E0; pg8::gemm_phase(ldsb, g, S, E0, tid); }
    }
#endif
#pragma unroll 1
    for (int ch2 = 0; ch2 < 3 * PROBE_FA; ++ch2) {
        const int ch = ch2 / PROBE_FA; const bool lastrep = (ch2 % PROBE_FA) == PROBE_FA - 1;
        const int rb = ch * 8192;
        if (IN(9 + 3 * ch)) {
        PHB;
            pg8::Gemm g{bufA + (size_t)rb * DM, Wug, DM, DM, DM}; pg8::StaticOrder S; S.init(8192, 2 * DFF, G, bx);
            pg8::EpiFfnA E{rstd_x1, rb, bufB, hup, hgate, args.in[23], args.in[24]};
            pg8::gemm_phase(ldsb, g, S, E, tid);
        }
        SEAM(9 + 3 * ch);
        if (lastrep && IN(10 + 3 * ch)) {
        PHB;
            const float* cw = args.in[23]; const float* cb = args.in[24];
            for (int i = gt; i < 128 * 2 * (DFF / 8); i += NGT) { const int f0 = (i % (DFF / 8)) * 8, sw = i / (DFF / 8), strip = sw >> 1, which = sw & 1;
                const int lrow = strip * 64 + (which ? 63 : 0), grow = rb + lrow, pos = pos_of(grow), len = len_of(grow);
                v4u up0, up1, up2;
                if (which == 0) { up1 = *(const GAS v4u*)(hup + ((size_t)strip * 4 + 0) * DFF + f0); up2 = *(const GAS v4u*)(hup + ((size_t)strip * 4 + 1) * DFF + f0);
                    up0 = (pos == 0) ? (v4u){0u, 0u, 0u, 0u} : *(const GAS v4u*)(hup + ((size_t)(strip - 1) * 4 + 3) * DFF + f0); }
                else { up0 = *(const GAS v4u*)(hup + ((size_t)strip * 4 + 2) * DFF + f0); up1 = *(const GAS v4u*)(hup + ((size_t)strip * 4 + 3) * DFF + f0);
                    up2 = (pos == len - 1) ? (v4u){0u, 0u, 0u, 0u} : *(const GAS v4u*)(hup + ((size_t)(strip + 1) * 4 + 0) * DFF + f0); }
                const v4u gt4 = *(const GAS v4u*)(hgate + ((size_t)strip * 2 + which) * DFF + f0);
                unsigned ow[4];
#pragma unroll
                for (int k = 0; k < 4; ++k) { const int f = f0 + 2 * k;
                    const float a0 = bflo(up0[k]), a1 = bflo(up1[k]), a2 = bflo(up2[k]), b0 = bfhi(up0[k]), b1 = bfhi(up1[k]), b2 = bfhi(up2[k]);
                    const float c0 = cw[f] * a0 + cw[DFF + f] * a1 + cw[2 * DFF + f] * a2 + cb[f], c1 = cw[f + 1] * b0 + cw[DFF + f + 1] * b1 + cw[2 * DFF + f + 1] * b2 + cb[f + 1];
                    ow[k] = pk2(c0 * sigmoidf_fast(c0) * bflo(gt4[k]), c1 * sigmoidf_fast(c1) * bfhi(gt4[k])); }
                *(GAS v4u*)(bufB + (size_t)lrow * DFF + f0) = (v4u){ow[0], ow[1], ow[2], ow[3]}; }
        }
        if (lastrep) SEAM(10 + 3 * ch);
        if (lastrep && IN(11 + 3 * ch)) {
        PHB;
            pg8::Gemm g{bufB, Wdn, DFF, DFF, DFF}; pg8::StaticOrder S; S.init(8192, DM, G, bx);
            pg8::EpiDown E{bufA, rb, stA};
            pg8::gemm_phase(ldsb, g, S, E, tid);
        }
        if (lastrep) SEAM(11 + 3 * ch);
    }

    if (IN(18)) {
        PHB;
        const float* gf = args.in[26];
        for (int m = gw; m < T; m += NGW) { const float s = wave_sum(stA[(size_t)m * 64 + lane]); const float rs = 1.0f / sqrtf(s * (1.0f / DM) + EPS);
            const GAS v4u* xr = (const GAS v4u*)(bufA + (size_t)m * DM) + lane; GAS f32x4* orow = (GAS f32x4*)(xoutf + (size_t)m * DM) + 2 * lane; const GAS f32x4* gr = (const GAS f32x4*)gf + 2 * lane;
#pragma unroll
            for (int j = 0; j < 8; ++j) { const v4u w = xr[64 * j]; const f32x4 g0 = gr[128 * j], g1 = gr[128 * j + 1];
                orow[128 * j] = (f32x4){bflo(w.x) * rs * g0[0], bfhi(w.x) * rs * g0[1], bflo(w.y) * rs * g0[2], bfhi(w.y) * rs * g0[3]};
                orow[128 * j + 1] = (f32x4){bflo(w.z) * rs * g1[0], bfhi(w.z) * rs * g1[1], bflo(w.w) * rs * g1[2], bfhi(w.w) * rs * g1[3]}; } }
    }
#undef IN
#undef SEAM
}

constexpr int N_PHASES = 19;
extern "C" void kernel_launch(void* const* d_in, const int* in_sizes, int n_in, void* d_out, int out_size, void* d_ws, size_t ws_size, hipStream_t stream) {
    static int grid = 0;
    if (grid == 0) {
        if (n_in != 27 || out_size != T * DM || ws_size < WS_END) { fprintf(stderr, "kernel_launch: unexpected shapes (n_in %d out %d ws %zu)\n", n_in, out_size, ws_size); grid = -1; return; }
        int dev = 0, cus = 0, per_cu = 0;
        if (hipGetDevice(&dev) != hipSuccess || hipDeviceGetAttribute(&cus, hipDeviceAttributeMultiprocessorCount, dev) != hipSuccess) { grid = -1; return; }
        if (hipFuncSetAttribute((const void*)enc_fwd, hipFuncAttributeMaxDynamicSharedMemorySize, LDS_BYTES) != hipSuccess) { fprintf(stderr, "kernel_launch: hipFuncSetAttribute failed\n"); grid = -1; return; }
        if (hipOccupancyMaxActiveBlocksPerMultiprocessor(&per_cu, (const void*)enc_fwd, NWAVES * 64, LDS_BYTES) != hipSuccess || per_cu < 1) { fprintf(stderr, "kernel_launch: occupancy query says %d\n", per_cu); }
        (void)hipGetLastError();
        grid = cus;
    }
    if (grid < 0) return;
    if (hipMemsetAsync((char*)d_ws + WS_CTL, 0, CTL_ZERO_BYTES, stream) != hipSuccess) return;
    Args a{};
    for (int i = 0; i < 27; ++i) a.in[i] = (const float*)d_in[i];
    a.out = (float*)d_out; a.ws = (unsigned char*)d_ws;
#ifndef MK_N_LAUNCHES
#define MK_N_LAUNCHES 1
#endif
    if (MK_N_LAUNCHES == 1) { a.ph_lo = 0; a.ph_hi = N_PHASES; hipLaunchKernelGGL(enc_fwd, dim3(grid), dim3(NWAVES * 64), LDS_BYTES, stream, a); }
    else { for (int p = 0; p < N_PHASES; ++p) { a.ph_lo = p; a.ph_hi = p + 1; hipLaunchKernelGGL(enc_fwd, dim3(grid), dim3(NWAVES * 64), LDS_BYTES, stream, a); } }
    const hipError_t le = hipPeekAtLastError();
    if (le != hipSuccess) fprintf(stderr, "kernel_launch: launch failed: %s\n", hipGetErrorName(le));
}
```

Baseline: 9.713 ms.

## Rewrite MLA attention with 16x16 MFMA and pre-transposed V layout

Result: no change. 9.672 ms (-0.4%).

```diff
diff --git a/kernel.hip b/kernel.hip
--- a/kernel.hip
+++ b/kernel.hip
@@ -272,13 +272,29 @@
     const float* rstd_kv; bf16_t* kv;
     __device__ __forceinline__ void midk(f32x4 (&)[2][2][4][2], const Unit&, int, int) const {}
     __device__ __forceinline__ void operator()(const f32x4 (&acc)[2][2][4][2], const Unit& u, int wr, int wc, int fr, int fq) const {
-        EPI_ROWS; const GAS float* rsp = (const GAS float*)(rstd_kv + row0); GAS bf16_t* op = (GAS bf16_t*)kv + (size_t)row0 * KVW + u.pn * 256 + wc * 32 + 8 * fq; LAUNDER(rsp); LAUNDER(op);
+        EPI_ROWS; const GAS float* rsp = (const GAS float*)(rstd_kv + row0); GAS bf16_t* op = (GAS bf16_t*)kv + (size_t)row0 * 2048 + u.pn * 256 + wc * 32 + 8 * fq; LAUNDER(rsp); LAUNDER(op);
 #pragma unroll
         for (int ai = 0; ai < 2; ++ai)
 #pragma unroll
             for (int m = 0; m < 4; ++m) { const float rs = rsp[ai * 128 + m * 16];
 #pragma unroll
-                for (int bj = 0; bj < 2; ++bj) *(GAS u32x4*)(op + (size_t)(ai * 128 + m * 16) * KVW + bj * 128) = pack8(acc[ai][bj][m][0] * rs, acc[ai][bj][m][1] * rs); }
+                for (int bj = 0; bj < 2; ++bj) *(GAS u32x4*)(op + (size_t)(ai * 128 + m * 16) * 2048 + bj * 128) = pack8(acc[ai][bj][m][0] * rs, acc[ai][bj][m][1] * rs); }
+    }
+};
+struct EpiVT {
+    static constexpr bool PERM = true, MIDK = false;
+    const float* rstd_kv; bf16_t* vt;
+    __device__ __forceinline__ void midk(f32x4 (&)[2][2][4][2], const Unit&, int, int) const {}
+    __device__ __forceinline__ void operator()(const f32x4 (&acc)[2][2][4][2], const Unit& u, int wr, int wc, int fr, int fq) const {
+        EPI_ROWS; const int c0 = u.pn * 256 + wc * 32 + 8 * fq; const GAS float* rsp = (const GAS float*)(rstd_kv + c0); GAS bf16_t* op = (GAS bf16_t*)vt + (size_t)row0 * T + c0; LAUNDER(rsp); LAUNDER(op);
+        GAS bf16_t* opp = op - 8 * fq + 16 * (fq & 1) + 4 * (fq >> 1);
+#pragma unroll
+        for (int bj = 0; bj < 2; ++bj) { const f32x4 r0 = *(const GAS f32x4*)(rsp + bj * 128), r1 = *(const GAS f32x4*)(rsp + bj * 128 + 4);
+#pragma unroll
+            for (int ai = 0; ai < 2; ++ai)
+#pragma unroll
+                for (int m = 0; m < 4; ++m) { const u32x4 w = pack8(acc[ai][bj][m][0] * r0, acc[ai][bj][m][1] * r1); GAS bf16_t* q_ = opp + (size_t)(ai * 128 + m * 16) * T + bj * 128;
+                    *(GAS u32x2*)q_ = (u32x2){w.x, w.y}; *(GAS u32x2*)(q_ + 8) = (u32x2){w.z, w.w}; } }
     }
 };
 struct EpiGlu {
@@ -407,246 +423,191 @@
 }
 
 namespace attn {
-using s16x4  = __attribute__((ext_vector_type(4))) short;
-using f32x16 = __attribute__((ext_vector_type(16))) float;
-using u32x4  = __attribute__((ext_vector_type(4))) unsigned;
-constexpr int NW = 8, QBLK = 32, KVBLK = 64;
+using f32x4v = __attribute__((ext_vector_type(4))) float;
+using u32x2v = __attribute__((ext_vector_type(2))) unsigned;
+using u32x4v = __attribute__((ext_vector_type(4))) unsigned;
+constexpr int NW = 8, KVBLK = 64;
 constexpr float SCALE = 0.07216878364870322f;
 constexpr float THR = 8.f;
-constexpr int LDQ = 3072, LDK = 4096, LDR = 64, LDO = 4096;
-constexpr int SHM_V = KVBLK * 128 * 2, SHM_K = KVBLK * 128 * 2, SHM_R = KVBLK * 64 * 2;
-constexpr int OFF_V = 0, OFF_K = 2 * SHM_V, OFF_R = OFF_K + 2 * SHM_K, OFF_WS = OFF_R + 2 * SHM_R, OFF_QR = OFF_WS + NW * 64 * 4, SHM_ATTN = OFF_QR + NW * 4096;
-#define KSWZ(row, colB) ((row) * 256 + ((colB) ^ (((row) & 15) << 4)))
-#define RSWZ(row, ch) ((row) * 128 + ((((ch) ^ (((row) >> 1) & 7))) << 4))
+constexpr int LDQ = 3072, LDK = 2048, LDR = 64, LDVT = T, LDO = 4096;
+constexpr int SHM_V = 128 * KVBLK * 2, SHM_K = KVBLK * 128 * 2, SHM_R = KVBLK * 64 * 2;
+constexpr int OFF_V = 0, OFF_K = 2 * SHM_V, OFF_R = OFF_K + 2 * SHM_K, OFF_QR = OFF_R + 2 * SHM_R, SHM_ATTN = OFF_QR + NW * 4096;
 #define SBAR() __builtin_amdgcn_sched_barrier(0)
+#define PIN(x) asm volatile("" : "+v"(x))
 __device__ __forceinline__ void glds16(const void* gsrc, unsigned lds_dst) { unsigned keep;
   asm volatile("s_mov_b32 %0, m0\n\ts_mov_b32 m0, %2\n\ts_nop 0\n\tglobal_load_lds_dwordx4 %1, off\n\ts_mov_b32 m0, %0" : "=&s"(keep) : "v"(gsrc), "s"(lds_dst) : "memory"); }
-__device__ __forceinline__ int crow(int r, int hi) { return (r & 3) + 8 * (r >> 2) + 4 * hi; }
 __device__ __forceinline__ unsigned cvtpk(float lo, float hi) { unsigned r; asm volatile("v_cvt_pk_bf16_f32 %0, %1, %2" : "=v"(r) : "v"(lo), "v"(hi)); return r; }
-
-__device__ __forceinline__ void partialSM(f32x16& p0, f32x16& p1, float& m_reg, float& mn, float& alpha) {
+__device__ __forceinline__ float xmax16(float v) { auto r = __builtin_amdgcn_permlane16_swap(__float_as_uint(v), __float_as_uint(v), false, false); return fmaxf(__uint_as_float(r[0]), __uint_as_float(r[1])); }
+__device__ __forceinline__ float xmax32(float v) { auto r = __builtin_amdgcn_permlane32_swap(__float_as_uint(v), __float_as_uint(v), false, false); return fmaxf(__uint_as_float(r[0]), __uint_as_float(r[1])); }
+__device__ __forceinline__ float xsum16(float v) { auto r = __builtin_amdgcn_permlane16_swap(__float_as_uint(v), __float_as_uint(v), false, false); return __uint_as_float(r[0]) + __uint_as_float(r[1]); }
+__device__ __forceinline__ float xsum32(float v) { auto r = __builtin_amdgcn_permlane32_swap(__float_as_uint(v), __float_as_uint(v), false, false); return __uint_as_float(r[0]) + __uint_as_float(r[1]); }
+#define MF16(A, B, C) __builtin_amdgcn_mfma_f32_16x16x32_bf16(A, B, C, 0, 0, 0)
+struct Lane { const LAS char* Kl; const LAS char* Rl; const LAS char* Vl; const LAS char* qrl; int ky, rz, vz; };
+template <int KB, int S> __device__ __forceinline__ bf16x8 kfrag(const Lane& L, int kst, int rst) {
+  if constexpr (S < 4) return *(const LAS bf16x8*)(L.Kl + kst + KB * 4096 + ((64 * S) ^ L.ky));
+  else return *(const LAS bf16x8*)(L.Rl + rst + KB * 2048 + ((64 * (S - 4)) ^ L.rz));
+}
+template <int DB, int C> __device__ __forceinline__ bf16x8 vfrag(const Lane& L, int vst) { return *(const LAS bf16x8*)(L.Vl + vst + DB * 2048 + ((64 * C) ^ L.rz)); }
+template <int QB, int S> __device__ __forceinline__ bf16x8 qfrag(const bf16x8 (&qn)[2][6], const Lane& L) { return qn[QB][S]; }
+template <int KB> __device__ __forceinline__ void qk_block_plain(f32x4v (&s)[2][4], const bf16x8 (&qn)[2][6], const Lane& L, int kst, int rst) {
+  bf16x8 k = kfrag<KB, 0>(L, kst, rst); s[0][KB] = MF16(k, (qfrag<0, 0>(qn, L)), ((f32x4v){0.f, 0.f, 0.f, 0.f})); s[1][KB] = MF16(k, (qfrag<1, 0>(qn, L)), ((f32x4v){0.f, 0.f, 0.f, 0.f}));
+  k = kfrag<KB, 1>(L, kst, rst); s[0][KB] = MF16(k, (qfrag<0, 1>(qn, L)), s[0][KB]); s[1][KB] = MF16(k, (qfrag<1, 1>(qn, L)), s[1][KB]);
+  k = kfrag<KB, 2>(L, kst, rst); s[0][KB] = MF16(k, (qfrag<0, 2>(qn, L)), s[0][KB]); s[1][KB] = MF16(k, (qfrag<1, 2>(qn, L)), s[1][KB]);
+  k = kfrag<KB, 3>(L, kst, rst); s[0][KB] = MF16(k, (qfrag<0, 3>(qn, L)), s[0][KB]); s[1][KB] = MF16(k, (qfrag<1, 3>(qn, L)), s[1][KB]);
+  k = kfrag<KB, 4>(L, kst, rst); s[0][KB] = MF16(k, (qfrag<0, 4>(qn, L)), s[0][KB]); s[1][KB] = MF16(k, (qfrag<1, 4>(qn, L)), s[1][KB]);
+  k = kfrag<KB, 5>(L, kst, rst); s[0][KB] = MF16(k, (qfrag<0, 5>(qn, L)), s[0][KB]); s[1][KB] = MF16(k, (qfrag<1, 5>(qn, L)), s[1][KB]);
+}
+template <int QB> __device__ __forceinline__ float rowmax(const f32x4v (&s)[2][4]) {
+  float m = fmaxf(fmaxf(s[QB][0][0], s[QB][0][1]), fmaxf(s[QB][0][2], s[QB][0][3]));
+#pragma unroll
+  for (int kb = 1; kb < 4; ++kb) m = fmaxf(m, fmaxf(fmaxf(s[QB][kb][0], s[QB][kb][1]), fmaxf(s[QB][kb][2], s[QB][kb][3])));
+  return m;
+}
+__device__ __forceinline__ void decide(float pm0, float pm1, float (&m)[2], float (&al)[2], float (&mnC)[2]) {
   constexpr float C = SCALE * 1.4426950408889634f;
-  float pmax = p0[0];
-#pragma unroll
-  for (int r = 1; r < 16; ++r) pmax = fmaxf(pmax, p0[r]);
-#pragma unroll
-  for (int r = 0; r < 16; ++r) pmax = fmaxf(pmax, p1[r]);
-  { auto rr = __builtin_amdgcn_permlane32_swap(__float_as_uint(pmax), __float_as_uint(pmax), false, false);
-    pmax = fmaxf(__uint_as_float(rr[0]), __uint_as_float(rr[1])); }
-  if (__builtin_expect(__all(pmax - m_reg <= THR / SCALE), 1)) { mn = m_reg; alpha = 1.f; }
-  else { mn = fmaxf(m_reg, pmax); alpha = __builtin_amdgcn_exp2f((m_reg - mn) * C); m_reg = mn; }
-  float mnC = -mn * C;
-#pragma unroll
-  for (int r = 0; r < 16; ++r) p0[r] = fmaf(p0[r], C, mnC);
-#pragma unroll
-  for (int r = 0; r < 16; ++r) p1[r] = fmaf(p1[r], C, mnC);
-#pragma unroll
-  for (int r = 0; r < 16; ++r) p0[r] = __builtin_amdgcn_exp2f(p0[r]);
-}
-__device__ __forceinline__ void finishSM(f32x16& p0, f32x16& p1, float alpha, float& l_reg, bf16x8& pa0, bf16x8& pa1, bf16x8& pa2, bf16x8& pa3) {
-#pragma unroll
-  for (int r = 0; r < 16; ++r) p1[r] = __builtin_amdgcn_exp2f(p1[r]);
-  float ps = 0;
-#pragma unroll
-  for (int r = 0; r < 16; ++r) ps += p0[r];
-#pragma unroll
-  for (int r = 0; r < 16; ++r) ps += p1[r];
-  { auto rr = __builtin_amdgcn_permlane32_swap(__float_as_uint(ps), __float_as_uint(ps), false, false);
-    ps = __uint_as_float(rr[0]) + __uint_as_float(rr[1]); }
-  l_reg = l_reg * alpha + ps;
-#define PK4(P, BASE, OUT) do { unsigned a0 = cvtpk(P[BASE + 0], P[BASE + 1]), a1 = cvtpk(P[BASE + 2], P[BASE + 3]);   \
-    unsigned b0 = cvtpk(P[BASE + 4], P[BASE + 5]), b1 = cvtpk(P[BASE + 6], P[BASE + 7]);                              \
-    auto r0 = __builtin_amdgcn_permlane32_swap(a0, b0, false, false); auto r1 = __builtin_amdgcn_permlane32_swap(a1, b1, false, false); \
-    u32x4 w = {r0[0], r1[0], r0[1], r1[1]}; OUT = *reinterpret_cast<bf16x8*>(&w); } while (0)
-  PK4(p0, 0, pa0); PK4(p0, 8, pa1); PK4(p1, 0, pa2); PK4(p1, 8, pa3);
-#undef PK4
-}
-__device__ __forceinline__ void qkt(f32x16& p0, f32x16& p1, const char* Ks, const char* Rs, const bf16x8* qr, const LAS char* qrl, int r32, int hi) {
-  p0 = f32x16{}; p1 = f32x16{};
-#pragma unroll
-  for (int g4 = 0; g4 < 2; ++g4) {
-#pragma unroll
-    for (int dd = 0; dd < 4; ++dd) { const int d0 = g4 * 4 + dd; const int cb = (d0 * 16 + hi * 8) * 2;
-      bf16x8 b0 = *reinterpret_cast<const bf16x8*>(Ks + KSWZ(r32, cb));
-      bf16x8 b1 = *reinterpret_cast<const bf16x8*>(Ks + KSWZ(32 + r32, cb));
-      p0 = __builtin_amdgcn_mfma_f32_32x32x16_bf16(b0, qr[d0], p0, 0, 0, 0);
-      p1 = __builtin_amdgcn_mfma_f32_32x32x16_bf16(b1, qr[d0], p1, 0, 0, 0); }
-    SBAR();
-  }
-#pragma unroll
-  for (int d0 = 0; d0 < 4; ++d0) { const int ch = d0 * 2 + hi;
-    bf16x8 b0 = *reinterpret_cast<const bf16x8*>(Rs + RSWZ(r32, ch));
-    bf16x8 b1 = *reinterpret_cast<const bf16x8*>(Rs + RSWZ(32 + r32, ch));
-    const bf16x8 qf = *(const LAS bf16x8*)(qrl + d0 * 1024);
-    p0 = __builtin_amdgcn_mfma_f32_32x32x16_bf16(b0, qf, p0, 0, 0, 0);
-    p1 = __builtin_amdgcn_mfma_f32_32x32x16_bf16(b1, qf, p1, 0, 0, 0); }
-}
-__device__ __forceinline__ int v_st(int k, int c) { const int kk = (k & ~0xC) | ((k & 4) << 1) | ((k & 8) >> 1); return ((kk >> 3) * 4 + (c >> 5)) * 512 + ((kk & 7) * 32 + (c & 31)) * 2; }
-__device__ __forceinline__ int v_rd_base(int lane) { return ((lane & 3) << 3) | (((lane >> 2) & 3) << 6) | (((lane >> 4) & 1) << 5) | (((lane >> 5) & 1) << 8); }
-constexpr int v_rd_off(int d0, int ks, int half) { return d0 * 512 + ks * 4096 + half * 2048; }
-template <int OFF> __device__ __forceinline__ s16x4 tr_read(int vb) {
-  s16x4 r; asm volatile("ds_read_b64_tr_b16 %0, %1 offset:%2" : "=&v"(r) : "v"(vb), "i"(OFF) : "memory"); return r;
-}
-template <int D0> __device__ __forceinline__ void pv_one(f32x16& od, int vb, bf16x8 pa0, bf16x8 pa1, bf16x8 pa2, bf16x8 pa3) {
-  const s16x4 l0 = tr_read<v_rd_off(D0, 0, 0)>(vb), h0 = tr_read<v_rd_off(D0, 0, 1)>(vb), l1 = tr_read<v_rd_off(D0, 1, 0)>(vb), h1 = tr_read<v_rd_off(D0, 1, 1)>(vb);
-  const s16x4 l2 = tr_read<v_rd_off(D0, 2, 0)>(vb), h2 = tr_read<v_rd_off(D0, 2, 1)>(vb), l3 = tr_read<v_rd_off(D0, 3, 0)>(vb), h3 = tr_read<v_rd_off(D0, 3, 1)>(vb);
-  asm volatile("s_waitcnt lgkmcnt(0)" ::: "memory"); SBAR();
-#define PK(L, H) (bf16x8){L[0], L[1], L[2], L[3], H[0], H[1], H[2], H[3]}
-  od = __builtin_amdgcn_mfma_f32_32x32x16_bf16(pa0, PK(l0, h0), od, 0, 0, 0);
-  od = __builtin_amdgcn_mfma_f32_32x32x16_bf16(pa1, PK(l1, h1), od, 0, 0, 0);
-  od = __builtin_amdgcn_mfma_f32_32x32x16_bf16(pa2, PK(l2, h2), od, 0, 0, 0);
-  od = __builtin_amdgcn_mfma_f32_32x32x16_bf16(pa3, PK(l3, h3), od, 0, 0, 0);
-#undef PK
-}
-__device__ __forceinline__ void pv_d0(f32x16* o, int vb, bf16x8 pa0, bf16x8 pa1, bf16x8 pa2, bf16x8 pa3) {
-  pv_one<0>(o[0], vb, pa0, pa1, pa2, pa3); pv_one<1>(o[1], vb, pa0, pa1, pa2, pa3); pv_one<2>(o[2], vb, pa0, pa1, pa2, pa3); pv_one<3>(o[3], vb, pa0, pa1, pa2, pa3);
-}
-
-typedef short v4i16_t __attribute__((ext_vector_type(4)));
-__device__ __forceinline__ s16x4 vtr(const LAS char* p) { return __builtin_bit_cast(s16x4, __builtin_amdgcn_ds_read_tr16_b64_v4i16((LAS v4i16_t*)p)); }
-#define PK4S(P, BASE, OUT) do { unsigned a0 = cvtpk(P[BASE + 0], P[BASE + 1]), a1 = cvtpk(P[BASE + 2], P[BASE + 3]);   \
-    unsigned b0 = cvtpk(P[BASE + 4], P[BASE + 5]), b1 = cvtpk(P[BASE + 6], P[BASE + 7]);                              \
-    auto r0 = __builtin_amdgcn_permlane32_swap(a0, b0, false, false); auto r1 = __builtin_amdgcn_permlane32_swap(a1, b1, false, false); \
-    u32x4 w = {r0[0], r1[0], r0[1], r1[1]}; OUT = *reinterpret_cast<bf16x8*>(&w); } while (0)
-__device__ __forceinline__ void attn_step(f32x16& c0, f32x16& c1, f32x16& q0, f32x16& q1, const LAS char* Kc, const LAS char* Rc, const LAS char* Vp,
-                                          const bf16x8* qr, const LAS char* qrl, f32x16* o, float alp, float& l_reg, float& m_reg, float& mnc, float& alc, int ky, int rz, int hi) {
+  pm0 = xmax32(xmax16(pm0)); pm1 = xmax32(xmax16(pm1));
+  if (__builtin_expect(__all((pm0 - m[0] <= THR / SCALE) && (pm1 - m[1] <= THR / SCALE)), 1)) { al[0] = 1.f; al[1] = 1.f; }
+  else { const float n0 = fmaxf(m[0], pm0), n1 = fmaxf(m[1], pm1); al[0] = __builtin_amdgcn_exp2f((m[0] - n0) * C); al[1] = __builtin_amdgcn_exp2f((m[1] - n1) * C); m[0] = n0; m[1] = n1; }
+  mnC[0] = -m[0] * C; mnC[1] = -m[1] * C;
+}
+__device__ __forceinline__ bf16x8 packp(const f32x4v a, const f32x4v b) { const u32x4v w = {cvtpk(a[0], a[1]), cvtpk(a[2], a[3]), cvtpk(b[0], b[1]), cvtpk(b[2], b[3])}; return __builtin_bit_cast(bf16x8, w); }
+
+__device__ __forceinline__ void attn_step(f32x4v (&c)[2][4], f32x4v (&p)[2][4], f32x4v (&o)[2][8], const bf16x8 (&qn)[2][6], const Lane& L, int kst, int rst, int vst,
+                                          const float (&alp)[2], float (&l)[2], float (&m)[2], float (&alc)[2]) {
   constexpr float C = SCALE * 1.4426950408889634f;
-  bf16x8 kf[2][2]; bf16x8 pa0, pa1, pa2, pa3; s16x4 vl[2][2], vh[2][2]; float ps = 0.f, pmax;
-#define KLD(SET, D0) do { const int ca_ = ((D0) * 32) ^ ky; kf[SET][0] = *(const LAS bf16x8*)(Kc + ca_); kf[SET][1] = *(const LAS bf16x8*)(Kc + 8192 + ca_); } while (0)
-#define RLD(SET, D) do { const int ca_ = ((((D) * 2 + hi) ^ rz) << 4); kf[SET][0] = *(const LAS bf16x8*)(Rc + ca_); kf[SET][1] = *(const LAS bf16x8*)(Rc + 4096 + ca_); } while (0)
-#define VLD(SET, D0, KP) do { vl[SET][0] = vtr(Vp + (D0) * 512 + (2 * (KP)) * 4096); vh[SET][0] = vtr(Vp + (D0) * 512 + (2 * (KP)) * 4096 + 2048); \
-    vl[SET][1] = vtr(Vp + (D0) * 512 + (2 * (KP) + 1) * 4096); vh[SET][1] = vtr(Vp + (D0) * 512 + (2 * (KP) + 1) * 4096 + 2048); } while (0)
-#define QKM(SET, QF) do { c0 = __builtin_amdgcn_mfma_f32_32x32x16_bf16(kf[SET][0], QF, c0, 0, 0, 0); c1 = __builtin_amdgcn_mfma_f32_32x32x16_bf16(kf[SET][1], QF, c1, 0, 0, 0); } while (0)
-#define VPK(SET, K) (bf16x8){vl[SET][K][0], vl[SET][K][1], vl[SET][K][2], vl[SET][K][3], vh[SET][K][0], vh[SET][K][1], vh[SET][K][2], vh[SET][K][3]}
-#define PVM(SET, D0, PA, PB) do { o[D0] = __builtin_amdgcn_mfma_f32_32x32x16_bf16(PA, VPK(SET, 0), o[D0], 0, 0, 0); o[D0] = __builtin_amdgcn_mfma_f32_32x32x16_bf16(PB, VPK(SET, 1), o[D0], 0, 0, 0); } while (0)
-#define PIN(x) asm volatile("" : "+v"(x))
-#define EXPQ1(B) do { _Pragma("unroll") for (int r_ = (B); r_ < (B) + 4; ++r_) q1[r_] = __builtin_amdgcn_exp2f(q1[r_]); } while (0)
-#define SUM8(P, B) do { _Pragma("unroll") for (int r_ = (B); r_ < (B) + 8; ++r_) ps += P[r_]; } while (0)
-#define EXPC0(B) do { _Pragma("unroll") for (int r_ = (B); r_ < (B) + 4; ++r_) c0[r_] = __builtin_amdgcn_exp2f(c0[r_]); } while (0)
-  KLD(0, 0); SBAR();
-  KLD(1, 1); c0 = __builtin_amdgcn_mfma_f32_32x32x16_bf16(kf[0][0], qr[0], f32x16{}, 0, 0, 0); c1 = __builtin_amdgcn_mfma_f32_32x32x16_bf16(kf[0][1], qr[0], f32x16{}, 0, 0, 0); EXPQ1(0); PIN(q1); SBAR();
-  KLD(0, 2); QKM(1, qr[1]); EXPQ1(4); PIN(q1); SBAR();
-  KLD(1, 3); QKM(0, qr[2]); EXPQ1(8); PIN(q1); SBAR();
-  KLD(0, 4); QKM(1, qr[3]); EXPQ1(12); PIN(q1); SBAR();
-  KLD(1, 5); QKM(0, qr[4]); SUM8(q0, 0); PIN(ps); SBAR();
-  KLD(0, 6); QKM(1, qr[5]); SUM8(q0, 8); PIN(ps); SBAR();
-  KLD(1, 7); QKM(0, qr[6]); SUM8(q1, 0); PIN(ps); SBAR();
-  RLD(0, 0); QKM(1, qr[7]); SUM8(q1, 8); PIN(ps); SBAR();
-  { RLD(1, 1); const bf16x8 qf = *(const LAS bf16x8*)(qrl); QKM(0, qf);
-    { auto rr = __builtin_amdgcn_permlane32_swap(__float_as_uint(ps), __float_as_uint(ps), false, false); ps = __uint_as_float(rr[0]) + __uint_as_float(rr[1]); }
-    l_reg = l_reg * alp + ps; PK4S(q0, 0, pa0); PIN(pa0); PIN(l_reg); } SBAR();
-  { RLD(0, 2); const bf16x8 qf = *(const LAS bf16x8*)(qrl + 1024); QKM(1, qf); PK4S(q0, 8, pa1); PIN(pa1); } SBAR();
-  { RLD(1, 3); const bf16x8 qf = *(const LAS bf16x8*)(qrl + 2048); QKM(0, qf); PK4S(q1, 0, pa2); PIN(pa2); } SBAR();
-  { VLD(0, 0, 0); const bf16x8 qf = *(const LAS bf16x8*)(qrl + 3072); QKM(1, qf); PK4S(q1, 8, pa3); PIN(pa3); } SBAR();
-  VLD(1, 0, 1); PVM(0, 0, pa0, pa1);
-  pmax = c0[0];
-#pragma unroll
-  for (int r = 1; r < 16; ++r) pmax = fmaxf(pmax, c0[r]);
-  PIN(pmax); SBAR();
-  VLD(0, 1, 0); PVM(1, 0, pa2, pa3);
-#pragma unroll
-  for (int r = 0; r < 16; ++r) pmax = fmaxf(pmax, c1[r]);
-  PIN(pmax); SBAR();
-  VLD(1, 1, 1); PVM(0, 1, pa0, pa1);
-  { auto rr = __builtin_amdgcn_permlane32_swap(__float_as_uint(pmax), __float_as_uint(pmax), false, false); pmax = fmaxf(__uint_as_float(rr[0]), __uint_as_float(rr[1])); }
-  if (__builtin_expect(__all(pmax - m_reg <= THR / SCALE), 1)) { mnc = m_reg; alc = 1.f; }
-  else { mnc = fmaxf(m_reg, pmax); alc = __builtin_amdgcn_exp2f((m_reg - mnc) * C); m_reg = mnc; }
-  const float mnC = -mnc * C;
-#pragma unroll
-  for (int r = 0; r < 16; ++r) c0[r] = fmaf(c0[r], C, mnC);
-  PIN(c0); SBAR();
-  VLD(0, 2, 0); PVM(1, 1, pa2, pa3);
-#pragma unroll
-  for (int r = 0; r < 16; ++r) c1[r] = fmaf(c1[r], C, mnC);
-  PIN(c1); SBAR();
-  VLD(1, 2, 1); PVM(0, 2, pa0, pa1); EXPC0(0); PIN(c0); SBAR();
-  VLD(0, 3, 0); PVM(1, 2, pa2, pa3); EXPC0(4); PIN(c0); SBAR();
-  VLD(1, 3, 1); PVM(0, 3, pa0, pa1); EXPC0(8); PIN(c0); SBAR();
-  PVM(1, 3, pa2, pa3); EXPC0(12); PIN(c0); SBAR();
-#undef KLD
-#undef RLD
-#undef VLD
-#undef QKM
-#undef VPK
-#undef PVM
-#undef EXPQ1
-#undef PIN
-#undef SUM8
-#undef EXPC0
-}
-
-__device__ __forceinline__ void attn_unit(const bf16* __restrict__ Qb, const bf16* __restrict__ Kh, const bf16* __restrict__ Vh, const bf16* __restrict__ Rh,
-                                          bf16* __restrict__ Ob, float* __restrict__ st, int seq, char* lds, int tid_in) {
-  const int wid = tid_in;
+  bf16x8 ka, kb_, kc, kd, P00, P01, P10, P11; float mnC[2];
+#define QKR(KB, S, FIRST, KX, KY) do { \
+    if (FIRST) { c[0][KB] = MF16(KX, (qfrag<0, S>(qn, L)), ((f32x4v){0.f, 0.f, 0.f, 0.f})); c[1][KB] = MF16(KX, (qfrag<1, S>(qn, L)), ((f32x4v){0.f, 0.f, 0.f, 0.f})); \
+                 c[0][KB + 1] = MF16(KY, (qfrag<0, S>(qn, L)), ((f32x4v){0.f, 0.f, 0.f, 0.f})); c[1][KB + 1] = MF16(KY, (qfrag<1, S>(qn, L)), ((f32x4v){0.f, 0.f, 0.f, 0.f})); } \
+    else { c[0][KB] = MF16(KX, (qfrag<0, S>(qn, L)), c[0][KB]); c[1][KB] = MF16(KX, (qfrag<1, S>(qn, L)), c[1][KB]); \
+           c[0][KB + 1] = MF16(KY, (qfrag<0, S>(qn, L)), c[0][KB + 1]); c[1][KB + 1] = MF16(KY, (qfrag<1, S>(qn, L)), c[1][KB + 1]); } } while (0)
+#define EXP4(V) do { V[0] = __builtin_amdgcn_exp2f(V[0]); V[1] = __builtin_amdgcn_exp2f(V[1]); V[2] = __builtin_amdgcn_exp2f(V[2]); V[3] = __builtin_amdgcn_exp2f(V[3]); } while (0)
+  ka = kfrag<0, 0>(L, kst, rst); kb_ = kfrag<1, 0>(L, kst, rst); SBAR();
+  kc = kfrag<0, 1>(L, kst, rst); kd = kfrag<1, 1>(L, kst, rst); QKR(0, 0, true, ka, kb_); EXP4(p[0][2]); PIN(p[0][2]); SBAR();
+  ka = kfrag<0, 2>(L, kst, rst); kb_ = kfrag<1, 2>(L, kst, rst); QKR(0, 1, false, kc, kd); EXP4(p[0][3]); PIN(p[0][3]); SBAR();
+  kc = kfrag<0, 3>(L, kst, rst); kd = kfrag<1, 3>(L, kst, rst); QKR(0, 2, false, ka, kb_); EXP4(p[1][2]); PIN(p[1][2]); SBAR();
+  ka = kfrag<0, 4>(L, kst, rst); kb_ = kfrag<1, 4>(L, kst, rst); QKR(0, 3, false, kc, kd); EXP4(p[1][3]); PIN(p[1][3]); SBAR();
+  kc = kfrag<0, 5>(L, kst, rst); kd = kfrag<1, 5>(L, kst, rst); QKR(0, 4, false, ka, kb_);
+  { float s = (p[0][0][0] + p[0][0][1]) + (p[0][0][2] + p[0][0][3]); s += (p[0][1][0] + p[0][1][1]) + (p[0][1][2] + p[0][1][3]); s += (p[0][2][0] + p[0][2][1]) + (p[0][2][2] + p[0][2][3]); s += (p[0][3][0] + p[0][3][1]) + (p[0][3][2] + p[0][3][3]);
+    l[0] = l[0] * alp[0] + s; PIN(l[0]); } SBAR();
+  ka = kfrag<2, 0>(L, kst, rst); kb_ = kfrag<3, 0>(L, kst, rst); QKR(0, 5, false, kc, kd);
+  { float s = (p[1][0][0] + p[1][0][1]) + (p[1][0][2] + p[1][0][3]); s += (p[1][1][0] + p[1][1][1]) + (p[1][1][2] + p[1][1][3]); s += (p[1][2][0] + p[1][2][1]) + (p[1][2][2] + p[1][2][3]); s += (p[1][3][0] + p[1][3][1]) + (p[1][3][2] + p[1][3][3]);
+    l[1] = l[1] * alp[1] + s; PIN(l[1]); } SBAR();
+  kc = kfrag<2, 1>(L, kst, rst); kd = kfrag<3, 1>(L, kst, rst); QKR(2, 0, true, ka, kb_); P00 = packp(p[0][0], p[0][1]); PIN(P00); SBAR();
+  ka = kfrag<2, 2>(L, kst, rst); kb_ = kfrag<3, 2>(L, kst, rst); QKR(2, 1, false, kc, kd); P01 = packp(p[0][2], p[0][3]); PIN(P01); SBAR();
+  kc = kfrag<2, 3>(L, kst, rst); kd = kfrag<3, 3>(L, kst, rst); QKR(2, 2, false, ka, kb_); P10 = packp(p[1][0], p[1][1]); PIN(P10); SBAR();
+  ka = kfrag<2, 4>(L, kst, rst); kb_ = kfrag<3, 4>(L, kst, rst); QKR(2, 3, false, kc, kd); P11 = packp(p[1][2], p[1][3]); PIN(P11); SBAR();
+  kc = kfrag<2, 5>(L, kst, rst); kd = kfrag<3, 5>(L, kst, rst); QKR(2, 4, false, ka, kb_); SBAR();
+  ka = vfrag<0, 0>(L, vst); kb_ = vfrag<1, 0>(L, vst); QKR(2, 5, false, kc, kd); SBAR();
+#define PVR(DB, VX, VY, PA, PB) do { o[0][DB] = MF16(VX, PA, o[0][DB]); o[1][DB] = MF16(VX, PB, o[1][DB]); o[0][DB + 1] = MF16(VY, PA, o[0][DB + 1]); o[1][DB + 1] = MF16(VY, PB, o[1][DB + 1]); } while (0)
+  float pm0, pm1;
+  kc = vfrag<2, 0>(L, vst); kd = vfrag<3, 0>(L, vst); PVR(0, ka, kb_, P00, P10); pm0 = rowmax<0>(c); PIN(pm0); SBAR();
+  ka = vfrag<4, 0>(L, vst); kb_ = vfrag<5, 0>(L, vst); PVR(2, kc, kd, P00, P10); pm1 = rowmax<1>(c); PIN(pm1); SBAR();
+  kc = vfrag<6, 0>(L, vst); kd = vfrag<7, 0>(L, vst); PVR(4, ka, kb_, P00, P10); decide(pm0, pm1, m, alc, mnC); SBAR();
+  ka = vfrag<0, 1>(L, vst); kb_ = vfrag<1, 1>(L, vst); PVR(6, kc, kd, P00, P10);
+#pragma unroll
+  for (int kb = 0; kb < 4; ++kb) { c[0][kb] = c[0][kb] * C + mnC[0]; PIN(c[0][kb]); } SBAR();
+  kc = vfrag<2, 1>(L, vst); kd = vfrag<3, 1>(L, vst); PVR(0, ka, kb_, P01, P11);
+#pragma unroll
+  for (int kb = 0; kb < 4; ++kb) { c[1][kb] = c[1][kb] * C + mnC[1]; PIN(c[1][kb]); } SBAR();
+  ka = vfrag<4, 1>(L, vst); kb_ = vfrag<5, 1>(L, vst); PVR(2, kc, kd, P01, P11); EXP4(c[0][0]); PIN(c[0][0]); SBAR();
+  kc = vfrag<6, 1>(L, vst); kd = vfrag<7, 1>(L, vst); PVR(4, ka, kb_, P01, P11); EXP4(c[0][1]); PIN(c[0][1]); SBAR();
+  PVR(6, kc, kd, P01, P11); EXP4(c[1][0]); EXP4(c[1][1]); PIN(c[1][0]); PIN(c[1][1]); SBAR();
+#undef QKR
+#undef PVR
+}
+
+__device__ __forceinline__ void attn_unit(const bf16* __restrict__ Qb, const bf16* __restrict__ Kh, const bf16* __restrict__ VTh, const bf16* __restrict__ Rh,
+                                          bf16* __restrict__ Ob, float* __restrict__ st, int seq, int k0g, char* lds, int wid) {
   int lane_l = (int)__builtin_amdgcn_mbcnt_hi(~0u, __builtin_amdgcn_mbcnt_lo(~0u, 0u)); asm volatile("" : "+v"(lane_l));
-  const int lane = lane_l, tid = wid * 64 + lane, r32 = lane & 31, hi = lane >> 5; (void)tid;
-  char* V_lds = lds + OFF_V; char* K_lds = lds + OFF_K; char* R_lds = lds + OFF_R;
-  float* ws = (float*)(lds + OFF_WS) + wid * 64; float* li_l = ws; float* al_l = ws + 32;
-  float m_reg = -1e30f, l_reg = 0; f32x16 o[4] = {}; bf16x8 qr[8];
-  const bf16* Qw = Qb + (long)(wid * QBLK + r32) * LDQ + hi * 8;
-#pragma unroll
-  for (int d0 = 0; d0 < 8; ++d0) qr[d0] = *(const GAS bf16x8*)(Qw + d0 * 16);
-  LAS char* qrl = (LAS char*)(lds + OFF_QR + wid * 4096 + lane * 16);
-#pragma unroll
-  for (int d0 = 0; d0 < 4; ++d0) *(LAS bf16x8*)(qrl + d0 * 1024) = *(const GAS bf16x8*)(Qw + (8 + d0) * 16);
+  const int lane = lane_l, l15 = lane & 15, kq = lane >> 4;
+  constexpr float C = SCALE * 1.4426950408889634f;
+  bf16x8 qn[2][6]; Lane L;
+  L.qrl = (const LAS char*)(lds + OFF_QR + wid * 4096 + lane * 16);
+  { const bf16* Qw = Qb + (long)(wid * 32 + l15) * LDQ + kq * 8;
+#pragma unroll
+    for (int qb = 0; qb < 2; ++qb) {
+#pragma unroll
+      for (int s = 0; s < 6; ++s) qn[qb][s] = *(const GAS bf16x8*)(Qw + (long)qb * 16 * LDQ + s * 32); } }
+  L.Kl = (const LAS char*)(lds + OFF_K) + l15 * 256; L.Rl = (const LAS char*)(lds + OFF_R) + l15 * 128; L.Vl = (const LAS char*)(lds + OFF_V) + l15 * 128;
+  L.ky = (kq ^ l15) << 4; L.rz = (kq ^ ((l15 >> 1) & 7)) << 4; L.vz = 0;
   unsigned kof0, kof1, rof, vof0, vof1;
   { const int q0 = wid, q1 = wid + 8;
     { const int row = 4 * q0 + (lane >> 4), ch = (lane & 15) ^ (row & 15); kof0 = (unsigned)(row * LDK + ch * 8) * 2u; }
     { const int row = 4 * q1 + (lane >> 4), ch = (lane & 15) ^ (row & 15); kof1 = (unsigned)(row * LDK + ch * 8) * 2u; }
     { const int row = 8 * q0 + (lane >> 3), ch = (lane & 7) ^ ((row >> 1) & 7); rof = (unsigned)(row * LDR + ch * 8) * 2u; }
-    { const int st = 2 * q0 + (lane >> 5), gi = lane & 31, kk = (st >> 2) * 8 + (gi >> 2), c = (st & 3) * 32 + (gi & 3) * 8, k = (kk & ~0xC) | ((kk & 4) << 1) | ((kk & 8) >> 1); vof0 = (unsigned)(k * LDK + c) * 2u; }
-    { const int st = 2 * q1 + (lane >> 5), gi = lane & 31, kk = (st >> 2) * 8 + (gi >> 2), c = (st & 3) * 32 + (gi & 3) * 8, k = (kk & ~0xC) | ((kk & 4) << 1) | ((kk & 8) >> 1); vof1 = (unsigned)(k * LDK + c) * 2u; } }
+    { const int row = 8 * q0 + (lane >> 3), ch = (lane & 7) ^ ((row >> 1) & 7); vof0 = (unsigned)(row * LDVT + ch * 8) * 2u; }
+    { const int row = 8 * q1 + (lane >> 3), ch = (lane & 7) ^ ((row >> 1) & 7); vof1 = (unsigned)(row * LDVT + ch * 8) * 2u; } }
   const unsigned lds0 = (unsigned)(uintptr_t)lds;
   const unsigned dK = (unsigned)__builtin_amdgcn_readfirstlane(lds0 + OFF_K + wid * 1024), dR = (unsigned)__builtin_amdgcn_readfirstlane(lds0 + OFF_R + wid * 1024), dV = (unsigned)__builtin_amdgcn_readfirstlane(lds0 + OFF_V + wid * 1024);
-#define DMA_KR(t, st) do { const char* kb_ = (const char*)Kh + (size_t)(t) * (KVBLK * LDK * 2); const char* rb_ = (const char*)Rh + (size_t)(t) * (KVBLK * LDR * 2); \
-    glds16(kb_ + kof0, dK + (st) * SHM_K); glds16(kb_ + kof1, dK + (st) * SHM_K + 8192); glds16(rb_ + rof, dR + (st) * SHM_R); } while (0)
-#define DMA_V(t, st) do { const char* vb_ = (const char*)Vh + (size_t)(t) * (KVBLK * LDK * 2); glds16(vb_ + vof0, dV + (st) * SHM_V); glds16(vb_ + vof1, dV + (st) * SHM_V + 8192); } while (0)
+  const char* VTk = (const char*)VTh + (size_t)k0g * 2;
+#define DMA_KR(t, s) do { const char* kb_ = (const char*)Kh + (size_t)(t) * (KVBLK * LDK * 2); const char* rb_ = (const char*)Rh + (size_t)(t) * (KVBLK * LDR * 2); \
+    glds16(kb_ + kof0, dK + (s) * SHM_K); glds16(kb_ + kof1, dK + (s) * SHM_K + 8192); glds16(rb_ + rof, dR + (s) * SHM_R); } while (0)
+#define DMA_V(t, s) do { const char* vb_ = VTk + (size_t)(t) * (KVBLK * 2); glds16(vb_ + vof0, dV + (s) * SHM_V); glds16(vb_ + vof1, dV + (s) * SHM_V + 8192); } while (0)
 #define WAIT_BAR() asm volatile("s_waitcnt vmcnt(0) lgkmcnt(0)\n\ts_barrier" ::: "memory")
-  const int vb0 = (int)(uintptr_t)V_lds + v_rd_base(lane);
-#define RESC(a) do { if (__any((a) < 1.f)) { if (hi == 0) al_l[r32] = (a); asm volatile("s_waitcnt lgkmcnt(0)" ::: "memory"); \
-    _Pragma("unroll") for (int d = 0; d < 4; ++d) _Pragma("unroll") for (int r = 0; r < 16; ++r) o[d][r] *= al_l[crow(r, hi)]; } } while (0)
-  f32x16 pA0, pA1, pB0, pB1; float mnA, mnB, alA, alB; bf16x8 pa0, pa1, pa2, pa3; const int NT = seq / KVBLK;
+#define RESC(a) do { if (__any(((a)[0] < 1.f) || ((a)[1] < 1.f))) { _Pragma("unroll") for (int d_ = 0; d_ < 8; ++d_) { o[0][d_] *= (a)[0]; o[1][d_] *= (a)[1]; } } } while (0)
+  f32x4v o[2][8], sA[2][4], sB[2][4]; float m[2] = {-1e30f, -1e30f}, l[2] = {0.f, 0.f}, alA[2], alB[2];
+#pragma unroll
+  for (int d = 0; d < 8; ++d) { o[0][d] = (f32x4v){0.f, 0.f, 0.f, 0.f}; o[1][d] = (f32x4v){0.f, 0.f, 0.f, 0.f}; }
+  const int NT = seq / KVBLK;
   DMA_KR(0, 0); DMA_V(0, 0); WAIT_BAR();
   DMA_KR(1, 1);
-  qkt(pA0, pA1, K_lds, R_lds, qr, qrl, r32, hi); partialSM(pA0, pA1, m_reg, mnA, alA);
+  qk_block_plain<0>(sA, qn, L, 0, 0); qk_block_plain<1>(sA, qn, L, 0, 0); qk_block_plain<2>(sA, qn, L, 0, 0); qk_block_plain<3>(sA, qn, L, 0, 0);
+  { float mnC[2]; decide(rowmax<0>(sA), rowmax<1>(sA), m, alA, mnC); alA[0] = 1.f; alA[1] = 1.f;
+#pragma unroll
+    for (int kb = 0; kb < 4; ++kb) { sA[0][kb] = sA[0][kb] * C + mnC[0]; sA[1][kb] = sA[1][kb] * C + mnC[1]; }
+#pragma unroll
+    for (int kb = 0; kb < 2; ++kb)
+#pragma unroll
+      for (int e = 0; e < 4; ++e) { sA[0][kb][e] = __builtin_amdgcn_exp2f(sA[0][kb][e]); sA[1][kb][e] = __builtin_amdgcn_exp2f(sA[1][kb][e]); } }
   WAIT_BAR();
-  const LAS char* Kc0 = (const LAS char*)K_lds + r32 * 256; const LAS char* Rc0 = (const LAS char*)R_lds + r32 * 128; const LAS char* Vp0 = (const LAS char*)V_lds + v_rd_base(lane);
-  const int ky = (hi * 16) ^ ((r32 & 15) << 4), rz = (r32 >> 1) & 7;
 #pragma unroll 1
   for (int j = 1; j + 1 < NT; j += 2) {
     DMA_KR(j + 1, 0); DMA_V(j, 1);
-    attn_step(pB0, pB1, pA0, pA1, Kc0 + SHM_K, Rc0 + SHM_R, Vp0, qr, qrl, o, alA, l_reg, m_reg, mnB, alB, ky, rz, hi);
+    attn_step(sB, sA, o, qn, L, SHM_K, SHM_R, 0, alA, l, m, alB);
     RESC(alB); WAIT_BAR();
     if (j + 2 < NT) DMA_KR(j + 2, 1);
     DMA_V(j + 1, 0);
-    attn_step(pA0, pA1, pB0, pB1, Kc0, Rc0, Vp0 + SHM_V, qr, qrl, o, alB, l_reg, m_reg, mnA, alA, ky, rz, hi);
+    attn_step(sA, sB, o, qn, L, 0, 0, SHM_V, alB, l, m, alA);
     RESC(alA); WAIT_BAR();
   }
   DMA_V(NT - 1, 1);
-  SBAR(); qkt(pB0, pB1, K_lds + SHM_K, R_lds + SHM_R, qr, qrl, r32, hi);
-  finishSM(pA0, pA1, alA, l_reg, pa0, pa1, pa2, pa3); SBAR();
-  pv_d0(o, vb0, pa0, pa1, pa2, pa3); partialSM(pB0, pB1, m_reg, mnB, alB);
+  attn_step(sB, sA, o, qn, L, SHM_K, SHM_R, 0, alA, l, m, alB);
   RESC(alB); WAIT_BAR();
-  finishSM(pB0, pB1, alB, l_reg, pa0, pa1, pa2, pa3); SBAR();
-  pv_d0(o, vb0 + SHM_V, pa0, pa1, pa2, pa3);
-  if (hi == 0) li_l[r32] = l_reg; asm volatile("s_waitcnt lgkmcnt(0)" ::: "memory");
-  int lane_e = (int)__builtin_amdgcn_mbcnt_hi(~0u, __builtin_amdgcn_mbcnt_lo(~0u, 0u)); asm volatile("" : "+v"(lane_e)); const int r32e = lane_e & 31, hie = lane_e >> 5;
-  GAS bf16* Ow = (GAS bf16*)Ob + (long)(wid * QBLK + 4 * hie) * LDO + r32e; GAS float* stw = (GAS float*)st + (long)(wid * QBLK + 4 * hie) * 16;
+  {
+#pragma unroll
+    for (int kb = 2; kb < 4; ++kb)
+#pragma unroll
+      for (int e = 0; e < 4; ++e) { sB[0][kb][e] = __builtin_amdgcn_exp2f(sB[0][kb][e]); sB[1][kb][e] = __builtin_amdgcn_exp2f(sB[1][kb][e]); }
+    float s0 = 0.f, s1 = 0.f;
+#pragma unroll
+    for (int kb = 0; kb < 4; ++kb) { s0 += (sB[0][kb][0] + sB[0][kb][1]) + (sB[0][kb][2] + sB[0][kb][3]); s1 += (sB[1][kb][0] + sB[1][kb][1]) + (sB[1][kb][2] + sB[1][kb][3]); }
+    l[0] = l[0] * alB[0] + s0; l[1] = l[1] * alB[1] + s1;
+    const bf16x8 P00 = packp(sB[0][0], sB[0][1]), P01 = packp(sB[0][2], sB[0][3]), P10 = packp(sB[1][0], sB[1][1]), P11 = packp(sB[1][2], sB[1][3]);
+#define PVD(DB) do { bf16x8 v0 = vfrag<DB, 0>(L, SHM_V), v1 = vfrag<DB, 1>(L, SHM_V); o[0][DB] = MF16(v0, P00, o[0][DB]); o[1][DB] = MF16(v0, P10, o[1][DB]); o[0][DB] = MF16(v1, P01, o[0][DB]); o[1][DB] = MF16(v1, P11, o[1][DB]); } while (0)
+    PVD(0); PVD(1); PVD(2); PVD(3); PVD(4); PVD(5); PVD(6); PVD(7);
+#undef PVD
+  }
+  int lane_e = (int)__builtin_amdgcn_mbcnt_hi(~0u, __builtin_amdgcn_mbcnt_lo(~0u, 0u)); asm volatile("" : "+v"(lane_e)); const int l15e = lane_e & 15, kqe = lane_e >> 4;
+  GAS bf16* Ow = (GAS bf16*)Ob + (long)(wid * 32 + l15e) * LDO + 4 * kqe; GAS float* stw = (GAS float*)st + (long)(wid * 32 + l15e) * 16;
   asm volatile("" : "+v"(Ow), "+v"(stw));
 #pragma unroll
-  for (int r = 0; r < 16; ++r) { const int ro = (r & 3) + 8 * (r >> 2); const float rl = __builtin_amdgcn_rcpf(li_l[ro + 4 * hie]); float ss = 0.f;
-#pragma unroll
-    for (int d0 = 0; d0 < 4; ++d0) { const float v = o[d0][r] * rl; ss += v * v; Ow[(long)ro * LDO + d0 * 32] = (bf16)f2bf(v); }
-    ss += __shfl_xor(ss, 1); ss += __shfl_xor(ss, 2); ss += __shfl_xor(ss, 4); ss += __shfl_xor(ss, 8); ss += __shfl_xor(ss, 16);
-    if (r32e == 0) stw[ro * 16] = ss; }
+  for (int qb = 0; qb < 2; ++qb) { const float lt = xsum32(xsum16(l[qb])); const float rl = __builtin_amdgcn_rcpf(lt); float ss = 0.f;
+#pragma unroll
+    for (int db = 0; db < 8; ++db) { const f32x4v v = o[qb][db] * rl; u32x2v w; w.x = cvtpk(v[0], v[1]); w.y = cvtpk(v[2], v[3]);
+      const float a0 = bflo(w.x), a1 = bfhi(w.x), a2 = bflo(w.y), a3 = bfhi(w.y); ss += (a0 * a0 + a1 * a1) + (a2 * a2 + a3 * a3);
+      *(GAS u32x2v*)(Ow + (long)(qb * 16) * LDO + db * 16) = w; }
+    ss = xsum32(xsum16(ss)); if (kqe == 0) stw[(long)(qb * 16) * 16] = ss; }
+  asm volatile("s_waitcnt lgkmcnt(0)\n\ts_barrier" ::: "memory");
 #undef DMA_KR
 #undef DMA_V
 #undef WAIT_BAR
 #undef RESC
 }
-#undef KSWZ
-#undef RSWZ
 #undef SBAR
+#undef PIN
+#undef MF16
+#undef EXP4
 }
 
 constexpr size_t MiB = 1u << 20;
@@ -676,7 +637,7 @@
 constexpr int CW_BAR = 4096;
 
 constexpr int NWAVES = 8;
-constexpr int RING_BYTES = 131072, LDSCTL_OFF = RING_BYTES, MISC_OFF = LDSCTL_OFF + 320, LDS_BYTES = 147456;
+constexpr int RING_BYTES = 131072, LDSCTL_OFF = 143360, MISC_OFF = LDSCTL_OFF + 320, LDS_BYTES = 147456;
 
 typedef GAS unsigned gu32;
 #define RLX_AGENT __ATOMIC_RELAXED, __HIP_MEMORY_SCOPE_AGENT
@@ -777,6 +738,7 @@
 struct RmId  { __device__ __forceinline__ int operator()(int n) const { return n; } };
 struct RmWin { __device__ __forceinline__ int operator()(int n) const { if (n < 2944) return n; if (n < 3456) return n + 128; const int i = n - 3456; return 3584 + (i < 32 ? 2 * i : 2 * (i - 32) + 1); } };
 struct RmQ   { __device__ __forceinline__ int operator()(int n) const { const int r = n % 192, hb = n - r; if (r < 128) return n; const int i = r - 128; return hb + 128 + (i < 32 ? 2 * i : 2 * (i - 32) + 1); } };
+struct RmKV  { __device__ __forceinline__ int operator()(int n) const { const int h = n >> 8, c = n & 255; return c < 128 ? h * 128 + c : 2048 + h * 128 + (c - 128); } };
 struct RmUp  { __device__ __forceinline__ int operator()(int n) const { return (n >> 7) * 256 + (n & 127); } };
 struct RmGate{ __device__ __forceinline__ int operator()(int n) const { return (n >> 7) * 256 + 128 + (n & 127); } };
 
@@ -905,6 +867,7 @@
 #define hgate ((bf16*)(wsl + WS_HGATE))
 #define X ((bf16*)(outl + OUT_X))
 #define kvb ((bf16*)(outl + OUT_KV))
+#define vtb ((bf16*)(outl + OUT_KV) + (size_t)T * 2048)
 #define xoutf ((float*)outl)
     for (int u = threadIdx.x; u < (LDS_BYTES - LDSCTL_OFF) / 4; u += NWAVES * 64) ((LAS unsigned*)(ldsb + LDSCTL_OFF))[u] = 0u;
     __syncthreads();
@@ -936,7 +899,7 @@
             if (r < I_IN) { transpose_item(args.in[2], 4096, 3520, Wi, args.in[3], args.in[3], 4096, RmWin(), scr, r, lane); continue; } r -= I_IN;
             if (r < I_GLU) { transpose_item(args.in[12], 2048, 2048, Wglu, nullptr, nullptr, 0, RmId(), scr, r, lane); continue; } r -= I_GLU;
             if (r < I_Q) { transpose_item(args.in[14], 896, 3072, Wq, args.in[13], args.in[13], 896, RmQ(), scr, r, lane); continue; } r -= I_Q;
-            if (r < I_KV) { transpose_item(args.in[16], 512, 4096, Wkv, args.in[15], args.in[15], 512, RmId(), scr, r, lane); continue; } r -= I_KV;
+            if (r < I_KV) { transpose_item(args.in[16], 512, 4096, Wkv, args.in[15], args.in[15], 512, RmKV(), scr, r, lane); continue; } r -= I_KV;
             if (r < I_OUT) { transpose_item(args.in[19], 4096, 4096, Wout, args.in[17], args.in[18], 2048, RmId(), scr, r, lane); continue; } r -= I_OUT;
             if (r < I_UP) { transpose_item(args.in[21], 4096, 11008, Wug, args.in[20], args.in[20], 4096, RmUp(), scr, r, lane); continue; } r -= I_UP;
             if (r < I_UP) { transpose_item(args.in[22], 4096, 11008, Wug, args.in[20], args.in[20], 4096, RmGate(), scr, r, lane); continue; } r -= I_UP;
@@ -1007,7 +970,8 @@
         __syncthreads();
         if (G == 256) { pg8::Gemm g{qlat, Wq, QLAT, QLAT, QLAT}; pg8::RangeOrder S{scan_cu ? (vcu >> 1) * 3 : 384 + (vcu >> 1) * 6, scan_cu ? 3 : 6, 12}; pg8::EpiQ E{rstd_q, bufA, ropetab}; pg8::gemm_phase(ldsb, g, S, E, tid); }
         else { pg8::Gemm g{qlat, Wq, QLAT, QLAT, QLAT}; pg8::StaticOrder S; S.init(T, QW, G, bx); pg8::EpiQ E{rstd_q, bufA, ropetab}; pg8::gemm_phase(ldsb, g, S, E, tid); }
-        { pg8::Gemm g{kvlat, Wkv, KVLAT, KVLAT, KVLAT}; pg8::StaticOrder S; S.init(T, KVW, G, bx); pg8::EpiKV E{rstd_kv, kvb}; pg8::gemm_phase(ldsb, g, S, E, tid); }
+        { pg8::Gemm g{kvlat, Wkv, KVLAT, KVLAT, KVLAT}; pg8::StaticOrder S; S.init(T, 2048, G, bx); pg8::EpiKV E{rstd_kv, kvb}; pg8::gemm_phase(ldsb, g, S, E, tid); }
+        { pg8::Gemm g{Wkv + (size_t)2048 * KVLAT, kvlat, KVLAT, KVLAT, KVLAT}; pg8::StaticOrder S; S.init(2048, T, G, bx); pg8::EpiVT E{rstd_kv, vtb}; pg8::gemm_phase(ldsb, g, S, E, tid); }
     }
     SEAM(3);
 
@@ -1027,14 +991,14 @@
 #ifndef NO_ATTN
         const int xcd = vcu >> 5, cc = vcu & 31; const int nun = (G == 256) ? 6 : (1536 - bx + G - 1) / G;
 #pragma unroll 1
-        for (int i2 = 0; i2 < PROBE_ATTN * nun; ++i2) { const int i = i2 % nun;
+        for (int i = 0; i < nun; ++i) {
             int bh, qb, seq, rowbase;
             if (G == 256) { if (i < 4) { bh = xcd * 4 + i; qb = cc; seq = 8192; } else { bh = xcd * 4 + 2 * (i - 4) + (cc >> 4); qb = cc & 15; seq = 4096; } }
             else { const int uidx = bx + i * G; if (uidx < 1024) { bh = uidx >> 5; qb = uidx & 31; seq = 8192; } else { const int v = uidx - 1024; bh = v >> 4; qb = v & 15; seq = 4096; } }
             const int b = bh >> 4, h = bh & 15; rowbase = (seq == 8192) ? b * 8192 : 16384 + b * 4096;
             __syncthreads();
-            attn::attn_unit(bufA + (size_t)(rowbase + qb * 256) * QW + h * 192, kvb + (size_t)rowbase * KVW + h * 256, kvb + (size_t)rowbase * KVW + h * 256 + 128,
-                            krope + (size_t)rowbase * 64, bufB + (size_t)(rowbase + qb * 256) * DM + 2048 + h * 128, stB + (size_t)(rowbase + qb * 256) * 16 + h, seq, (char*)lds, wave0);
+            attn::attn_unit(bufA + (size_t)(rowbase + qb * 256) * QW + h * 192, kvb + (size_t)rowbase * 2048 + h * 128, vtb + (size_t)(h * 128) * T,
+                            krope + (size_t)rowbase * 64, bufB + (size_t)(rowbase + qb * 256) * DM + 2048 + h * 128, stB + (size_t)(rowbase + qb * 256) * 16 + h, seq, rowbase, (char*)lds, wave0);
         }
 #endif
     }
@@ -1071,6 +1035,12 @@
     }
     SEAM(8);
 
+#ifdef PROBE_DOWN
+    if (IN(9)) { PHB;
+#pragma unroll 1
+        for (int ch = 0; ch < 3; ++ch) { pg8::Gemm g{bufB, Wdn, DFF, DFF, DFF}; pg8::StaticOrder S; S.init(8192, DM, G, bx); pg8::EpiNull E0; pg8::gemm_phase(ldsb, g, S, E0, tid); }
+    }
+#endif
 #ifdef PROBE_KLOOP
     if (IN(9)) {
         PHB;
```
